# Performance work log

Hardware: AMD Instinct MI355X
Metric: run time of the kernel (lower is better)

The kernel has to match this reference:

```python
"""Hybrid decoder layer (Hymba-style parallel head groups) with DeepNorm post-normalisation.

Per layer i (post-norm, alpha = (2*DEPTH)**0.25):
  h <- LN_a(alpha*h + 0.5*SwiGLU_1(h))                 macaron half-step FFN
  u  = h @ W_in                                         single combined projection, columns split by head group
  att = MoBA block-sparse causal attention (16 heads) with shared T5 relative-position bias
  rw  = RWKV-7 time mixing (16 heads, 64x64 matrix state per head)
  h <- LN_b(alpha*h + concat(att, rw) @ W_out)
  h <- LN_c(alpha*h + 0.5*SwiGLU_2(h))                 macaron half-step FFN
  h <- LN_d(alpha*h + sigmoid(h @ W_g + b_g) * (p[i] @ W_p))   per-layer input embedding

Inputs: x (BATCH, SEQ, D_MODEL), p (DEPTH, BATCH, SEQ, 256), per-layer parameters stacked on a
leading DEPTH axis, one relative-bias table (32, 16) shared by all layers.
Output: (BATCH, SEQ, D_MODEL).
"""
import math
import jax
import jax.numpy as jnp
from jax import lax

D_MODEL = 2048
BATCH = 2
SEQ = 4096
DEPTH = 1

HEAD_DIM = 64
ATT_HEADS = 16
RWKV_HEADS = 16
ATT_WIDTH = ATT_HEADS * HEAD_DIM
RWKV_WIDTH = RWKV_HEADS * HEAD_DIM
MIX_WIDTH = ATT_WIDTH + RWKV_WIDTH
MOBA_BLOCK = 256
MOBA_TOPK = 3
Q_CHUNK = 128
REL_BUCKETS = 32
REL_MAX_DIST = 128
DECAY_LORA = 64
AAA_LORA = 64
GATE_LORA = 160
RWKV_COLS = 3 * RWKV_WIDTH + DECAY_LORA + AAA_LORA + GATE_LORA
IN_COLS = 3 * ATT_WIDTH + RWKV_COLS
D_FF = 5632
PLE_DIM = 256
LN_EPS = 1e-5
GN_EPS = 64e-5
NEG = -1e30
DEEPNORM_ALPHA = (2 * DEPTH) ** 0.25
DEEPNORM_BETA = (8 * DEPTH) ** -0.25


def layer_norm(x, g, b):
    xf = x.astype(jnp.float32)
    mu = xf.mean(-1, keepdims=True)
    var = jnp.square(xf - mu).mean(-1, keepdims=True)
    return (xf - mu) * lax.rsqrt(var + LN_EPS) * g + b


def swiglu(x, w_gate, w_up, w_down):
    return (jax.nn.silu(x @ w_gate) * (x @ w_up)) @ w_down


def rel_bucket(dist):
    max_exact = REL_BUCKETS // 2
    n = jnp.maximum(dist, 0)
    nf = jnp.maximum(n, 1).astype(jnp.float32)
    large = max_exact + (jnp.log(nf / max_exact) / math.log(REL_MAX_DIST / max_exact)
                         * (REL_BUCKETS - max_exact)).astype(jnp.int32)
    large = jnp.minimum(large, REL_BUCKETS - 1)
    return jnp.where(n < max_exact, n, large)


def moba_attention(q, k, v, rel_bias):
    B, H, S, Dh = q.shape
    nb = -(-S // MOBA_BLOCK)
    pad = nb * MOBA_BLOCK - S
    kp = jnp.pad(k, ((0, 0), (0, 0), (0, pad), (0, 0)))
    vp = jnp.pad(v, ((0, 0), (0, 0), (0, pad), (0, 0)))
    k_blk = kp.reshape(B, H, nb, MOBA_BLOCK, Dh)
    v_blk = vp.reshape(B, H, nb, MOBA_BLOCK, Dh)
    k_mean = k_blk.mean(axis=3)
    topk = min(MOBA_TOPK, nb)
    bias_hb = rel_bias.T.astype(jnp.float32)
    head_idx = jnp.arange(H)[None, :, None, None, None]
    offs = jnp.arange(MOBA_BLOCK)
    scale = Dh ** -0.5
    gather = jax.vmap(jax.vmap(lambda blocks, idx: blocks[idx]))

    def chunk(c):
        q0 = c * Q_CHUNK
        qc = lax.dynamic_slice_in_dim(q, q0, Q_CHUNK, axis=2)
        q_pos = q0 + jnp.arange(Q_CHUNK)
        own = q0 // MOBA_BLOCK
        gate = jnp.einsum('bhqd,bhnd->bhqn', qc, k_mean)
        gate = jnp.where(jnp.arange(nb) < own, gate, -jnp.inf)
        _, sel = lax.top_k(gate, topk)
        sel_ok = jnp.arange(topk) < own
        ks = gather(k_blk, sel)
        vs = gather(v_blk, sel)
        s_sel = jnp.einsum('bhqd,bhqnld->bhqnl', qc, ks) * scale
        k_pos_sel = sel[..., None] * MOBA_BLOCK + offs
        b_sel = bias_hb[head_idx, rel_bucket(q_pos[None, None, :, None, None] - k_pos_sel)]
        s_sel = jnp.where(sel_ok[:, None], s_sel + b_sel, NEG)
        k_own = lax.dynamic_slice_in_dim(kp, own * MOBA_BLOCK, MOBA_BLOCK, axis=2)
        v_own = lax.dynamic_slice_in_dim(vp, own * MOBA_BLOCK, MOBA_BLOCK, axis=2)
        dist_own = q_pos[:, None] - (own * MOBA_BLOCK + offs)[None, :]
        s_own = jnp.einsum('bhqd,bhld->bhql', qc, k_own) * scale
        s_own = jnp.where(dist_own >= 0, s_own + bias_hb[:, rel_bucket(dist_own)], NEG)
        n_sel = topk * MOBA_BLOCK
        logits = jnp.concatenate([s_sel.reshape(B, H, Q_CHUNK, n_sel), s_own], axis=-1)
        probs = jax.nn.softmax(logits, axis=-1)
        p_sel = probs[..., :n_sel].reshape(B, H, Q_CHUNK, topk, MOBA_BLOCK)
        p_own = probs[..., n_sel:]
        return (jnp.einsum('bhqnl,bhqnld->bhqd', p_sel, vs)
                + jnp.einsum('bhql,bhld->bhqd', p_own, v_own))

    outs = lax.map(chunk, jnp.arange(S // Q_CHUNK))
    return outs.transpose(1, 2, 0, 3, 4).reshape(B, H, S, Dh)


def rwkv7_time_mix(u, shift_mix, w0, w2, a0, a2, g2, k_k, k_a, r_k, gn_g, gn_b):
    u = u.astype(jnp.float32)
    B, S, _ = u.shape
    H, N, C = RWKV_HEADS, HEAD_DIM, RWKV_WIDTH
    prev = jnp.pad(u, ((0, 0), (1, 0), (0, 0)))[:, :-1]
    u = u + (prev - u) * shift_mix
    r = u[..., 0:C]
    k = u[..., C:2 * C]
    v = u[..., 2 * C:3 * C]
    wd = u[..., 3 * C:3 * C + DECAY_LORA]
    ad = u[..., 3 * C + DECAY_LORA:3 * C + DECAY_LORA + AAA_LORA]
    gd = u[..., 3 * C + DECAY_LORA + AAA_LORA:]
    w_log = -jax.nn.softplus(-(w0 + jnp.tanh(wd) @ w2)) - 0.5
    decay = jnp.exp(-jnp.exp(w_log))
    a = jax.nn.sigmoid(a0 + ad @ a2)
    g = jax.nn.sigmoid(gd) @ g2
    kk = (k * k_k).reshape(B, S, H, N)
    kk = kk / jnp.maximum(jnp.linalg.norm(kk, axis=-1, keepdims=True), 1e-12)
    k = k * (1.0 + (a - 1.0) * k_a)
    hd = lambda t: t.reshape(B, S, H, N)
    r_h, k_h, v_h, w_h, a_h = hd(r), hd(k), hd(v), hd(decay), hd(a)

    def step(state, inp):
        r_t, w_t, k_t, v_t, aa_t, bb_t = inp
        sa = jnp.einsum('bhij,bhj->bhi', state, aa_t)
        state = (state * w_t[:, :, None, :] + sa[..., None] * bb_t[:, :, None, :]
                 + v_t[..., None] * k_t[:, :, None, :])
        return state, jnp.einsum('bhij,bhj->bhi', state, r_t)

    xs = tuple(t.transpose(1, 0, 2, 3) for t in (r_h, w_h, k_h, v_h, -kk, kk * a_h))
    _, ys = lax.scan(step, jnp.zeros((B, H, N, N), jnp.float32), xs)
    y = ys.transpose(1, 0, 2, 3)
    mu = y.mean(-1, keepdims=True)
    var = jnp.square(y - mu).mean(-1, keepdims=True)
    y = ((y - mu) * lax.rsqrt(var + GN_EPS)).reshape(B, S, C) * gn_g + gn_b
    bonus = (r_h * k_h * r_k).sum(-1, keepdims=True) * v_h
    return (y + bonus.reshape(B, S, C)) * g


def setup_inputs(seed: int = 0) -> dict:
    key = jax.random.key(seed)
    ks = iter(jax.random.split(key, 40))
    nrm = lambda shape, s: jax.random.normal(next(ks), shape, jnp.float32) * s
    gain = lambda shape: 1.0 + nrm(shape, 0.02)
    L = DEPTH
    col_scale = jnp.concatenate([
        jnp.ones((2 * ATT_WIDTH,), jnp.float32),
        jnp.full((ATT_WIDTH,), DEEPNORM_BETA, jnp.float32),
        jnp.ones((2 * RWKV_WIDTH,), jnp.float32),
        jnp.full((RWKV_WIDTH,), DEEPNORM_BETA, jnp.float32),
        jnp.ones((DECAY_LORA + AAA_LORA + GATE_LORA,), jnp.float32)])
    return {
        "x": nrm((BATCH, SEQ, D_MODEL), 1.0),
        "p": nrm((DEPTH, BATCH, SEQ, PLE_DIM), 1.0),
        "ffn1_w_gate": nrm((L, D_MODEL, D_FF), D_MODEL ** -0.5),
        "ffn1_w_up": nrm((L, D_MODEL, D_FF), D_MODEL ** -0.5),
        "ffn1_w_down": nrm((L, D_FF, D_MODEL), DEEPNORM_BETA * D_FF ** -0.5),
        "ln1_g": gain((L, D_MODEL)),
        "ln1_b": nrm((L, D_MODEL), 0.02),
        "w_in": nrm((L, D_MODEL, IN_COLS), D_MODEL ** -0.5) * col_scale,
        "rel_bias": nrm((REL_BUCKETS, ATT_HEADS), 0.5),
        "shift_mix": jax.random.uniform(next(ks), (L, RWKV_COLS), jnp.float32),
        "decay_w0": jax.random.uniform(next(ks), (L, RWKV_WIDTH), jnp.float32, -6.0, 1.0),
        "decay_w2": nrm((L, DECAY_LORA, RWKV_WIDTH), 0.5 * DECAY_LORA ** -0.5),
        "a_a0": nrm((L, RWKV_WIDTH), 0.1),
        "a_a2": nrm((L, AAA_LORA, RWKV_WIDTH), 0.5 * AAA_LORA ** -0.5),
        "gate_g2": nrm((L, GATE_LORA, RWKV_WIDTH), GATE_LORA ** -0.5),
        "k_k": 0.85 + nrm((L, RWKV_WIDTH), 0.05),
        "k_a": 1.0 + nrm((L, RWKV_WIDTH), 0.05),
        "r_k": nrm((L, RWKV_HEADS, HEAD_DIM), 0.1),
        "gn_g": gain((L, RWKV_WIDTH)),
        "gn_b": nrm((L, RWKV_WIDTH), 0.02),
        "w_out": nrm((L, MIX_WIDTH, D_MODEL), DEEPNORM_BETA * MIX_WIDTH ** -0.5),
        "ln2_g": gain((L, D_MODEL)),
        "ln2_b": nrm((L, D_MODEL), 0.02),
        "ffn2_w_gate": nrm((L, D_MODEL, D_FF), D_MODEL ** -0.5),
        "ffn2_w_up": nrm((L, D_MODEL, D_FF), D_MODEL ** -0.5),
        "ffn2_w_down": nrm((L, D_FF, D_MODEL), DEEPNORM_BETA * D_FF ** -0.5),
        "ln3_g": gain((L, D_MODEL)),
        "ln3_b": nrm((L, D_MODEL), 0.02),
        "ple_w_up": nrm((L, PLE_DIM, D_MODEL), DEEPNORM_BETA * PLE_DIM ** -0.5),
        "ple_w_gate": nrm((L, D_MODEL, D_MODEL), D_MODEL ** -0.5),
        "ple_b_gate": nrm((L, D_MODEL), 0.02),
        "ln4_g": gain((L, D_MODEL)),
        "ln4_b": nrm((L, D_MODEL), 0.02),
    }


def reference(x, p, ffn1_w_gate, ffn1_w_up, ffn1_w_down, ln1_g, ln1_b, w_in, rel_bias,
              shift_mix, decay_w0, decay_w2, a_a0, a_a2, gate_g2, k_k, k_a, r_k, gn_g, gn_b,
              w_out, ln2_g, ln2_b, ffn2_w_gate, ffn2_w_up, ffn2_w_down, ln3_g, ln3_b,
              ple_w_up, ple_w_gate, ple_b_gate, ln4_g, ln4_b):
    B, S, _ = x.shape
    h = x.astype(jnp.float32)
    alpha = DEEPNORM_ALPHA
    for i in range(DEPTH):
        h = layer_norm(alpha * h + 0.5 * swiglu(h, ffn1_w_gate[i], ffn1_w_up[i], ffn1_w_down[i]),
                       ln1_g[i], ln1_b[i])
        u = (h @ w_in[i]).astype(jnp.float32)
        heads = lambda t: t.reshape(B, S, ATT_HEADS, HEAD_DIM).transpose(0, 2, 1, 3)
        q = heads(u[..., 0:ATT_WIDTH])
        k = heads(u[..., ATT_WIDTH:2 * ATT_WIDTH])
        v = heads(u[..., 2 * ATT_WIDTH:3 * ATT_WIDTH])
        att = moba_attention(q, k, v, rel_bias)
        att = att.transpose(0, 2, 1, 3).reshape(B, S, ATT_WIDTH)
        rw = rwkv7_time_mix(u[..., 3 * ATT_WIDTH:], shift_mix[i], decay_w0[i], decay_w2[i],
                            a_a0[i], a_a2[i], gate_g2[i], k_k[i], k_a[i], r_k[i], gn_g[i], gn_b[i])
        mix = jnp.concatenate([att, rw], axis=-1) @ w_out[i]
        h = layer_norm(alpha * h + mix, ln2_g[i], ln2_b[i])
        h = layer_norm(alpha * h + 0.5 * swiglu(h, ffn2_w_gate[i], ffn2_w_up[i], ffn2_w_down[i]),
                       ln3_g[i], ln3_b[i])
        e = p[i].astype(jnp.float32) @ ple_w_up[i]
        gate = jax.nn.sigmoid(h @ ple_w_gate[i] + ple_b_gate[i])
        h = layer_norm(alpha * h + gate * e, ln4_g[i], ln4_b[i])
    return h.astype(x.dtype)
```

## Files before the change

kernel.hip:

```cpp
#include <hip/hip_runtime.h>
#include <cstdio>
#include <cstdint>
namespace pg8 {
#define PG8_LAS __attribute__((address_space(3)))
typedef unsigned short bf16_t;
typedef short bf16x8 __attribute__((ext_vector_type(8)));
typedef float f32x4 __attribute__((ext_vector_type(4)));
typedef unsigned u32x4 __attribute__((ext_vector_type(4)));
constexpr int BM = 256, BK = 64, HALF = 128, HTB = HALF * BK * 2  , STAGE_BYTES = 8 * HTB, NXCD = 8, WGM = 8;

__host__ __device__ __forceinline__ int lds_byte(int r, int c) { const int st = (r >> 4) * 2 + (c >> 5), rr = r & 15, cc = c & 31, ob = rr * 64 + cc * 2; return st * 1024 + (ob ^ (((ob >> 9) & 1) << 5)); }
__host__ __device__ __forceinline__ void stage_rc(int b, int& R, int& C) { const int st = b / 1024, sb = b % 1024, swz = sb ^ (((sb >> 9) & 1) << 5); R = (st >> 1) * 16 + swz / 64; C = (st & 1) * 32 + (swz % 64) / 2; }
__host__ __device__ __forceinline__ int perm32(int rho) { const int n = rho >> 4, i = rho & 15; return 8 * (i >> 2) + 4 * n + (i & 3); }

struct Unit { int pm, pn; };
struct Gemm { const bf16_t* A; const bf16_t* Bt; int M, N, K; };

struct StaticOrder {
    int nM, nN, nwg, G, c;
    __host__ __device__ void init(int M, int N, int G_, int c_) { nM = M / BM; nN = N / BM; nwg = nM * nN; G = G_; c = c_; }
    __host__ __device__ bool next(int i, Unit& u) const {
        const long L = (long)i * G + c; if (L >= nwg) return false;
        int wgid = (int)L; { const int q = nwg / NXCD, r = nwg % NXCD, xcd = wgid % NXCD, off = wgid / NXCD; wgid = (xcd < r ? xcd * (q + 1) : r * (q + 1) + (xcd - r) * q) + off; }
        const int nig = WGM * nN, gid = wgid / nig, fm = gid * WGM, gsz = (nM - fm) < WGM ? (nM - fm) : WGM;
        u.pm = fm + ((wgid % nig) % gsz); u.pn = (wgid % nig) / gsz; return true;
    }
    __device__ __forceinline__ void a_ready(const Unit&) const {}
    __device__ __forceinline__ void done(const Unit&) const {}
};

__device__ __forceinline__ unsigned cvt_pk_bf16(float lo, float hi) { unsigned r; asm volatile("v_cvt_pk_bf16_f32 %0, %1, %2" : "=v"(r) : "v"(lo), "v"(hi)); return r; }
typedef float f32x2 __attribute__((ext_vector_type(2)));
__device__ __forceinline__ f32x2 gelu_pk(f32x2 v) {
    const f32x2 av = __builtin_elementwise_abs(v), d = av * 0.2316418882f + 1.0f;
    f32x2 t; t.x = __builtin_amdgcn_rcpf(d.x); t.y = __builtin_amdgcn_rcpf(d.y);
    f32x2 q = t * 0.5307027145f + (-0.7265760135f); q = q * t + 0.7107068705f; q = q * t + (-0.142248368f); q = q * t + 0.127414796f; q = q * t;
    const f32x2 s = (v * v) * (-0.72134752044f);
    f32x2 e; e.x = __builtin_amdgcn_exp2f(s.x); e.y = __builtin_amdgcn_exp2f(s.y);
    const f32x2 m = v * (q * e), r = v - m;
    f32x2 o; o.x = v.x < 0.f ? m.x : r.x; o.y = v.y < 0.f ? m.y : r.y; return o;
}

template <int ACT  > struct EpiBf16 {
    static constexpr bool PERM = true, AFTER_DRAIN = false; static_assert(ACT == 0 || ACT == 1, "EpiBf16: ACT is 0 (none) or 1 (gelu_pk)");
    bf16_t* O; int ldc; const float* bias; int split_cols; size_t split_stride; float scale0;
    __device__ __forceinline__ void operator()(const f32x4 (&acc)[2][2][4][2], const Unit& u, int wr, int wc, int fr, int fq) const {
        const int row0 = u.pm * BM + wr * 64 + fr; int colt = u.pn * BM; bf16_t* base = O;
        float sc = 1.f; if (split_cols) { const int t = colt / split_cols; base += (size_t)t * split_stride; colt -= t * split_cols; if (t == 0) sc = scale0; }
        const int col0 = colt + wc * 32 + 8 * fq, bcol0 = u.pn * BM + wc * 32 + 8 * fq;
        f32x4 bv[2][2];
#pragma unroll
        for (int bj = 0; bj < 2; ++bj)
#pragma unroll
            for (int n = 0; n < 2; ++n) bv[bj][n] = bias ? *(const f32x4*)(bias + bcol0 + bj * HALF + 4 * n) : (f32x4){0.f, 0.f, 0.f, 0.f};
#pragma unroll
        for (int ai = 0; ai < 2; ++ai)
#pragma unroll
            for (int m = 0; m < 4; ++m) { bf16_t* rowp = base + (size_t)(row0 + ai * HALF + m * 16) * ldc + col0;
#pragma unroll
                for (int bj = 0; bj < 2; ++bj) { f32x4 v0 = acc[ai][bj][m][0] + bv[bj][0], v1 = acc[ai][bj][m][1] + bv[bj][1];
                    if (ACT == 1) { f32x2 a = gelu_pk((f32x2){v0[0], v0[1]}), b = gelu_pk((f32x2){v0[2], v0[3]}), c = gelu_pk((f32x2){v1[0], v1[1]}), d = gelu_pk((f32x2){v1[2], v1[3]});
                        v0 = (f32x4){a.x, a.y, b.x, b.y}; v1 = (f32x4){c.x, c.y, d.x, d.y}; }
                    v0 = v0 * sc; v1 = v1 * sc; u32x4 w; w.x = cvt_pk_bf16(v0[0], v0[1]); w.y = cvt_pk_bf16(v0[2], v0[3]); w.z = cvt_pk_bf16(v1[0], v1[1]); w.w = cvt_pk_bf16(v1[2], v1[3]);
                    *(u32x4*)(rowp + bj * HALF) = w; } }
    }
};
__device__ __forceinline__ float sigmoid_f(float x) { return __builtin_amdgcn_rcpf(1.0f + __builtin_amdgcn_exp2f(-1.4426950408889634f * x)); }
struct EpiSwiGLU {
    static constexpr bool PERM = true, AFTER_DRAIN = false;
    bf16_t* O; int ldc;
    __device__ __forceinline__ void operator()(const f32x4 (&acc)[2][2][4][2], const Unit& u, int wr, int wc, int fr, int fq) const {
        const int row0 = u.pm * BM + wr * 64 + fr; const int col0 = u.pn * HALF + wc * 32 + 8 * fq;
#pragma unroll
        for (int ai = 0; ai < 2; ++ai)
#pragma unroll
            for (int m = 0; m < 4; ++m) { bf16_t* rowp = O + (size_t)(row0 + ai * HALF + m * 16) * ldc + col0;
                const f32x4 g0 = acc[ai][0][m][0], g1 = acc[ai][0][m][1], u0 = acc[ai][1][m][0], u1 = acc[ai][1][m][1];
                f32x4 h0, h1;
#pragma unroll
                for (int i = 0; i < 4; ++i) { h0[i] = g0[i] * sigmoid_f(g0[i]) * u0[i]; h1[i] = g1[i] * sigmoid_f(g1[i]) * u1[i]; }
                u32x4 w; w.x = cvt_pk_bf16(h0[0], h0[1]); w.y = cvt_pk_bf16(h0[2], h0[3]); w.z = cvt_pk_bf16(h1[0], h1[1]); w.w = cvt_pk_bf16(h1[2], h1[3]);
                *(u32x4*)rowp = w; }
    }
};
struct EpiResid {
    static constexpr bool PERM = false, AFTER_DRAIN = false;
    const float* base; float* out; int ldc; float alpha, s;
    __device__ __forceinline__ void operator()(const f32x4 (&acc)[2][2][4][2], const Unit& u, int wr, int wc, int fr, int fq) const {
        const int col0 = u.pn * BM + wc * 32 + 4 * fq;
#pragma unroll
        for (int ai = 0; ai < 2; ++ai)
#pragma unroll
            for (int m = 0; m < 4; ++m) { const size_t off = (size_t)(u.pm * BM + ai * HALF + wr * 64 + m * 16 + fr) * ldc + col0;
#pragma unroll
                for (int bj = 0; bj < 2; ++bj)
#pragma unroll
                    for (int n = 0; n < 2; ++n) { const f32x4 bs = *(const f32x4*)(base + off + bj * HALF + n * 16);
                        *(f32x4*)(out + off + bj * HALF + n * 16) = bs * alpha + acc[ai][bj][m][n] * s; }
                if (m & 1) asm volatile("" ::: "memory"); }
    }
};
struct EpiPle {
    static constexpr bool PERM = false, AFTER_DRAIN = false;
    const float* base; float* out; const bf16_t* e; const float* bias; int ldc; float alpha;
    __device__ __forceinline__ void operator()(const f32x4 (&acc)[2][2][4][2], const Unit& u, int wr, int wc, int fr, int fq) const {
        typedef unsigned u32x2v __attribute__((ext_vector_type(2)));
        const int col0 = u.pn * BM + wc * 32 + 4 * fq;
        f32x4 bv[2][2];
#pragma unroll
        for (int bj = 0; bj < 2; ++bj)
#pragma unroll
            for (int n = 0; n < 2; ++n) bv[bj][n] = *(const f32x4*)(bias + col0 + bj * HALF + n * 16);
#pragma unroll
        for (int ai = 0; ai < 2; ++ai)
#pragma unroll
            for (int m = 0; m < 4; ++m) { const size_t off = (size_t)(u.pm * BM + ai * HALF + wr * 64 + m * 16 + fr) * ldc + col0;
#pragma unroll
                for (int bj = 0; bj < 2; ++bj)
#pragma unroll
                    for (int n = 0; n < 2; ++n) { const f32x4 bs = *(const f32x4*)(base + off + bj * HALF + n * 16);
                        const u32x2v ew = *(const u32x2v*)(e + off + bj * HALF + n * 16);
                        f32x4 ev; ev[0] = __uint_as_float(ew.x << 16); ev[1] = __uint_as_float(ew.x & 0xffff0000u); ev[2] = __uint_as_float(ew.y << 16); ev[3] = __uint_as_float(ew.y & 0xffff0000u);
                        const f32x4 a = acc[ai][bj][m][n] + bv[bj][n]; f32x4 o;
#pragma unroll
                        for (int i = 0; i < 4; ++i) o[i] = bs[i] * alpha + sigmoid_f(a[i]) * ev[i];
                        *(f32x4*)(out + off + bj * HALF + n * 16) = o; }
                if (m & 1) asm volatile("" ::: "memory"); }
    }
};
template <class Epi, class Sched, bool ALIGN_EPI = false, bool SP2 = false>
__device__ __forceinline__ void gemm_phase(PG8_LAS unsigned char* lds, const Gemm g, const Sched& S, const Epi& E) {
    const int tid = threadIdx.x, wid = __builtin_amdgcn_readfirstlane(tid >> 6), lane = tid & 63, wr = wid >> 2, wc = wid & 3, fr = lane & 15, fq = lane >> 4;
    const int K = g.K, nt = K / BK;
    unsigned voffA[2], voffB[2];
#pragma unroll
    for (int i = 0; i < 2; ++i) { int R, C; stage_rc(tid * 16 + i * 8192, R, C); const int Rb = Epi::PERM ? ((R & ~31) + perm32(R & 31)) : R;
        voffA[i] = (unsigned)(R * K + C) * 2u; voffB[i] = (unsigned)(Rb * K + C) * 2u; }
    const size_t kstep = (size_t)(BK * 2);
    const size_t hstep = (size_t)HALF * K * 2;
    const size_t tstep = 2 * hstep;
    const unsigned ldsw = (unsigned)wid * 1024u;
    const int aoff = lds_byte(wr * 64 + fr, fq * 8), boff = lds_byte(wc * 32 + fr, fq * 8);
#define PG8_SA(b, h) (((b) * 2 + (h)) * HTB)
#define PG8_SB(b, h) ((4 + (b) * 2 + (h)) * HTB)
#define PG8_STAGE(bufoff, gbase, voff) do { _Pragma("unroll") for (int _i = 0; _i < 2; ++_i) \
        __builtin_amdgcn_global_load_lds((const unsigned*)((const char*)(gbase) + (voff)[_i]), (PG8_LAS unsigned*)(lds + (bufoff) + ldsw + _i * 8192), 16, 0, 0); } while (0)
#define PG8_LDA(dst, b, h) do { _Pragma("unroll") for (int m = 0; m < 4; ++m) _Pragma("unroll") for (int k = 0; k < 2; ++k) dst[m][k] = *(const PG8_LAS bf16x8*)(lds + PG8_SA(b, h) + aoff + m * 2048 + k * 1024); } while (0)
#define PG8_LDB(dst, b, h) do { _Pragma("unroll") for (int n = 0; n < 2; ++n) _Pragma("unroll") for (int k = 0; k < 2; ++k) dst[n][k] = *(const PG8_LAS bf16x8*)(lds + PG8_SB(b, h) + boff + n * 2048 + k * 1024); } while (0)
#define PG8_MMA(ai, bj, At, Bt) do { __builtin_amdgcn_s_setprio(1); _Pragma("unroll") for (int m = 0; m < 4; ++m) _Pragma("unroll") for (int n = 0; n < 2; ++n) _Pragma("unroll") for (int k = 0; k < 2; ++k) \
        acc[ai][bj][m][n] = __builtin_amdgcn_mfma_f32_16x16x32_bf16(Bt[n][k], At[m][k], acc[ai][bj][m][n], 0, 0, 0); __builtin_amdgcn_s_setprio(0); } while (0)
#define PG8_WAIT_V(n) asm volatile("s_waitcnt vmcnt(" #n ")" ::: "memory")
#define PG8_WAIT_L(n) asm volatile("s_waitcnt lgkmcnt(" #n ")" ::: "memory")
#define PG8_BAR __builtin_amdgcn_s_barrier()
#define PG8_SCHED __builtin_amdgcn_sched_barrier(0)
    Unit cur, nxt; int ui = 0;
    if (!S.next(0, cur)) return;
    f32x4 acc[2][2][4][2];
#pragma unroll
    for (int a = 0; a < 2; ++a)
#pragma unroll
        for (int b = 0; b < 2; ++b)
#pragma unroll
            for (int m = 0; m < 4; ++m)
#pragma unroll
                for (int n = 0; n < 2; ++n) acc[a][b][m][n] = (f32x4){0.f, 0.f, 0.f, 0.f};
    bf16x8 At[4][2], B0[2][2], B1[2][2];
    const char* cA = (const char*)g.A + (size_t)cur.pm * tstep; const char* cB = (const char*)g.Bt + (size_t)cur.pn * tstep;
    S.a_ready(cur);
    if constexpr (SP2) {
        PG8_STAGE(PG8_SB(0, 0), cB, voffB); PG8_STAGE(PG8_SB(0, 1), cB + hstep, voffB); PG8_STAGE(PG8_SA(0, 0), cA, voffA); PG8_STAGE(PG8_SA(0, 1), cA + hstep, voffA);
        if (wr == 1) PG8_BAR;
        PG8_WAIT_V(2); PG8_BAR;
        PG8_STAGE(PG8_SB(1, 0), cB + kstep, voffB); PG8_STAGE(PG8_SA(1, 0), cA + kstep, voffA); PG8_STAGE(PG8_SB(1, 1), cB + hstep + kstep, voffB);
        PG8_WAIT_V(6); PG8_BAR;
    } else {
        PG8_STAGE(PG8_SB(0, 0), cB, voffB); PG8_STAGE(PG8_SA(0, 0), cA, voffA); PG8_STAGE(PG8_SB(0, 1), cB + hstep, voffB); PG8_STAGE(PG8_SA(0, 1), cA + hstep, voffA);
        if (wr == 1) PG8_BAR;
        PG8_WAIT_V(4); PG8_BAR;
        PG8_STAGE(PG8_SB(1, 0), cB + kstep, voffB); PG8_STAGE(PG8_SA(1, 0), cA + kstep, voffA); PG8_STAGE(PG8_SB(1, 1), cB + hstep + kstep, voffB);
        PG8_WAIT_V(6); PG8_BAR;
    }
    for (;;) {
        const bool has_next = S.next(ui + 1, nxt);
        const char* nA = has_next ? (const char*)g.A + (size_t)nxt.pm * tstep : cA; const char* nB = has_next ? (const char*)g.Bt + (size_t)nxt.pn * tstep : cB;
        for (int t = 0; t < nt; t += 2) {
            const bool last = (t == nt - 2);
            const char* a1 = cA + (size_t)(t + 1) * kstep;
            const char* a2 = last ? nA : cA + (size_t)(t + 2) * kstep; const char* b2 = last ? nB : cB + (size_t)(t + 2) * kstep;
            const char* a3 = a2 + kstep; const char* b3 = b2 + kstep;
            if (last && has_next) S.a_ready(nxt);
            if constexpr (SP2) {
            PG8_LDB(B0, 0, 0); PG8_LDB(B1, 0, 1); PG8_SCHED; PG8_LDA(At, 0, 0); PG8_STAGE(PG8_SA(1, 1), a1 + hstep, voffA);
            PG8_WAIT_V(8); PG8_WAIT_L(0); PG8_BAR; PG8_MMA(0, 0, At, B0); PG8_MMA(0, 1, At, B1); PG8_BAR; PG8_SCHED;
            PG8_LDA(At, 0, 1); PG8_STAGE(PG8_SB(0, 0), b2, voffB); PG8_STAGE(PG8_SB(0, 1), b2 + hstep, voffB); PG8_STAGE(PG8_SA(0, 0), a2, voffA);
            PG8_WAIT_V(8); PG8_WAIT_L(0); PG8_BAR; PG8_MMA(1, 0, At, B0); PG8_MMA(1, 1, At, B1); PG8_BAR; PG8_SCHED;
            PG8_LDB(B0, 1, 0); PG8_LDB(B1, 1, 1); PG8_SCHED; PG8_LDA(At, 1, 0); PG8_STAGE(PG8_SA(0, 1), a2 + hstep, voffA);
            PG8_WAIT_V(8); PG8_WAIT_L(0); PG8_BAR; PG8_MMA(0, 0, At, B0); PG8_MMA(0, 1, At, B1); PG8_BAR; PG8_SCHED;
            PG8_LDA(At, 1, 1); PG8_STAGE(PG8_SB(1, 0), b3, voffB); PG8_STAGE(PG8_SB(1, 1), b3 + hstep, voffB); PG8_STAGE(PG8_SA(1, 0), a3, voffA);
            PG8_WAIT_V(8); PG8_WAIT_L(0); PG8_BAR; PG8_MMA(1, 0, At, B0); PG8_MMA(1, 1, At, B1); PG8_BAR; PG8_SCHED;
            } else {
            PG8_LDB(B0, 0, 0); PG8_SCHED; PG8_LDA(At, 0, 0); PG8_STAGE(PG8_SA(1, 1), a1 + hstep, voffA);
            PG8_WAIT_L(8); PG8_BAR; PG8_WAIT_L(0); PG8_MMA(0, 0, At, B0); PG8_BAR; PG8_SCHED;
            PG8_LDB(B1, 0, 1); PG8_STAGE(PG8_SB(0, 0), b2, voffB);
            PG8_BAR; PG8_WAIT_L(0); PG8_MMA(0, 1, At, B1); PG8_BAR;
            PG8_LDA(At, 0, 1); PG8_STAGE(PG8_SA(0, 0), a2, voffA);
            PG8_BAR; PG8_WAIT_L(0); PG8_MMA(1, 0, At, B0); PG8_BAR; PG8_SCHED;
            PG8_STAGE(PG8_SB(0, 1), b2 + hstep, voffB);
            PG8_WAIT_V(6); PG8_BAR; PG8_MMA(1, 1, At, B1); PG8_BAR;
            PG8_LDB(B0, 1, 0); PG8_SCHED; PG8_LDA(At, 1, 0); PG8_STAGE(PG8_SA(0, 1), a2 + hstep, voffA);
            PG8_WAIT_L(8); PG8_BAR; PG8_WAIT_L(0); PG8_MMA(0, 0, At, B0); PG8_BAR; PG8_SCHED;
            PG8_LDB(B1, 1, 1); PG8_STAGE(PG8_SB(1, 0), b3, voffB);
            PG8_BAR; PG8_WAIT_L(0); PG8_MMA(0, 1, At, B1); PG8_BAR;
            PG8_LDA(At, 1, 1); PG8_STAGE(PG8_SA(1, 0), a3, voffA);
            PG8_BAR; PG8_WAIT_L(0); PG8_MMA(1, 0, At, B0); PG8_BAR; PG8_SCHED;
            PG8_STAGE(PG8_SB(1, 1), b3 + hstep, voffB);
            PG8_WAIT_V(6); PG8_BAR; PG8_MMA(1, 1, At, B1); PG8_BAR;
            }
        }
        if constexpr (ALIGN_EPI) { if (wr == 0) PG8_BAR; }
        if constexpr (!Epi::AFTER_DRAIN) { E(acc, cur, wr, wc, fr, fq); S.done(cur); }
        if (!has_next) break;
#pragma unroll
        for (int a = 0; a < 2; ++a)
#pragma unroll
            for (int b = 0; b < 2; ++b)
#pragma unroll
                for (int m = 0; m < 4; ++m)
#pragma unroll
                    for (int n = 0; n < 2; ++n) acc[a][b][m][n] = (f32x4){0.f, 0.f, 0.f, 0.f};
        cur = nxt; cA = nA; cB = nB; ++ui;
        if constexpr (ALIGN_EPI) { if (wr == 1) PG8_BAR; }
    }
    PG8_WAIT_V(0);
    if constexpr (!ALIGN_EPI) { if (wr == 0) PG8_BAR; }
    PG8_BAR;
    if constexpr (Epi::AFTER_DRAIN) { E.fused(acc, cur, wr, wc, fr, fq, lds, wid, lane); S.done(cur); }
#undef PG8_SA
#undef PG8_SB
#undef PG8_STAGE
#undef PG8_LDA
#undef PG8_LDB
#undef PG8_MMA
#undef PG8_WAIT_V
#undef PG8_WAIT_L
#undef PG8_BAR
#undef PG8_SCHED
}
}

constexpr int NWAVES = 8, NT = NWAVES * 64;
constexpr int BATCH = 2, SEQ = 4096, DM = 2048, M = BATCH * SEQ;
constexpr int DFF = 5632, NGU = 2 * DFF;
constexpr int INC = 6432, INP = 6656;
constexpr int AW = 1024, RW = 1024, NH = 16, HD = 64;
constexpr int PLE = 256;
constexpr int UQ = 0, UK = 1024, UV = 2048, UR = 3072;
constexpr float LN_EPS = 1e-5f, GN_EPS = 64e-5f;
constexpr float ALPHA = 1.189207115002721f;
constexpr float LOG2E = 1.4426950408889634f;

constexpr size_t MiB = 1u << 20;
constexpr size_t WS_CTL = 0, CTL_ZERO_BYTES = 1 * MiB;
constexpr size_t WS_WGU = 2 * MiB;
constexpr size_t WS_WD = 46 * MiB;
constexpr size_t WS_WIN = 68 * MiB;
constexpr size_t WS_WOUT = 94 * MiB;
constexpr size_t WS_WPG = 102 * MiB;
constexpr size_t WS_WPU = 110 * MiB;
constexpr size_t WS_SMALL = 111 * MiB;
constexpr size_t WS_XB = 112 * MiB;
constexpr size_t WS_BIG = 144 * MiB;
constexpr size_t WS_MIX = 248 * MiB;
constexpr size_t WS_SCAN = 280 * MiB;
constexpr size_t WS_PB = 392 * MiB;
constexpr size_t WS_END = 396 * MiB;
constexpr size_t SM_W2T = 0, SM_A2T = 131072, SM_G2T = 262144, SM_KMEAN = 655360;
constexpr size_t WS_BONUS = 1 * MiB;
static_assert(SM_G2T + 1024 * 192 * 2 <= SM_KMEAN && SM_KMEAN + 2 * 16 * 16 * 64 * 2 <= MiB, "small map");
constexpr int CW_TMO = 0, CW_BAR = 4096, CW_QUEUE = 8192;

constexpr int RING_BYTES = 131072;
constexpr int LDSCTL_OFF = RING_BYTES, MISC_OFF = LDSCTL_OFF + 320;
constexpr int LDS_BYTES = 147456;

#define GAS __attribute__((address_space(1)))
#define LAS __attribute__((address_space(3)))
typedef unsigned short bf16;
typedef unsigned v4u __attribute__((ext_vector_type(4)));
typedef unsigned v2u __attribute__((ext_vector_type(2)));
typedef float f32x4 __attribute__((ext_vector_type(4)));
typedef float f32x16 __attribute__((ext_vector_type(16)));
typedef short bf16x8 __attribute__((ext_vector_type(8)));
typedef short s16x4 __attribute__((ext_vector_type(4)));
typedef GAS unsigned gu32;
#define RLX_AGENT __ATOMIC_RELAXED, __HIP_MEMORY_SCOPE_AGENT
#define LDS_WAIT() asm volatile("s_waitcnt lgkmcnt(0)" ::: "memory")
#define VM_WAIT() asm volatile("s_waitcnt vmcnt(0)" ::: "memory")
__device__ __forceinline__ unsigned f2bf(float f) { unsigned u = __builtin_bit_cast(unsigned, f); return (u + 0x7fffu + ((u >> 16) & 1u)) >> 16; }
__device__ __forceinline__ unsigned pk2(float lo, float hi) { return f2bf(lo) | (f2bf(hi) << 16); }
__device__ __forceinline__ float bf2f(unsigned short b) { return __uint_as_float((unsigned)b << 16); }
__device__ __forceinline__ float bflo(unsigned w) { return __uint_as_float(w << 16); }
__device__ __forceinline__ float bfhi(unsigned w) { return __uint_as_float(w & 0xffff0000u); }

#define XB_TMO      128
#define XB_XCNT(j)  (256  + 64 * (j))
#define XB_XSUB(j)  (1280 + 64 * (j))
#define XB_XGEN(j)  (2304 + 64 * (j))
#define XB_TOP      3328
#define XB_TOPGEN   3392
#define XCD_BAR_WORDS 3456
#define XB_SPIN_CAP (1u << 18)
__device__ __forceinline__ unsigned xb_ld(unsigned* p)              { return __hip_atomic_load(p, __ATOMIC_RELAXED, __HIP_MEMORY_SCOPE_AGENT); }
__device__ __forceinline__ unsigned xb_add(unsigned* p, unsigned v) { return __hip_atomic_fetch_add(p, v, __ATOMIC_RELAXED, __HIP_MEMORY_SCOPE_AGENT); }
__device__ __forceinline__ unsigned xb_xcc_id() { return (unsigned)__builtin_amdgcn_s_getreg((3 << 11) | 20) & 0xFu; }
#define XB_SPIN(cond, bar) do { unsigned _sp = 0; while (cond) { __builtin_amdgcn_s_sleep(1); \
    if ((++_sp & 255u) == 0u) { if (xb_ld(&(bar)[XB_TMO])) break; if (_sp > XB_SPIN_CAP) { atomicAdd(&(bar)[XB_TMO], 1u); break; } } } } while (0)
struct XcdBarrier { unsigned* bar; unsigned x; volatile LAS unsigned* st; };
__device__ __forceinline__ XcdBarrier xcd_barrier_post(unsigned* bar, volatile LAS unsigned* st) {
    XcdBarrier b; b.bar = bar; b.x = xb_xcc_id(); b.st = st;
    if (threadIdx.x == 0) (void)xb_add(&bar[XB_XCNT(b.x)], 1u);
    return b;
}
__device__ __forceinline__ void xcd_barrier_complete(unsigned* bar, unsigned x, unsigned& nloc, unsigned& nx) {
    const unsigned G = gridDim.x * gridDim.y * gridDim.z;
    unsigned sum, cnt, mine, sp = 0u;
    for (;;) {
        sum = 0u; cnt = 0u; mine = 0u;
#pragma unroll
        for (unsigned j = 0; j < 16; ++j) { const unsigned c = xb_ld(&bar[XB_XCNT(j)]); sum += c; cnt += (c > 0u) ? 1u : 0u; mine = (j == x) ? c : mine; }
        if (sum == G) break;
        __builtin_amdgcn_s_sleep(1);
        if ((++sp & 255u) == 0u) { if (xb_ld(&bar[XB_TMO])) break; if (sp > XB_SPIN_CAP) { atomicAdd(&bar[XB_TMO], 1u); break; } }
    }
    nloc = mine > 0u ? mine : 1u; nx = cnt > 0u ? cnt : 1u;
}
__device__ __forceinline__ void xcd_barrier(const XcdBarrier& b) {
    asm volatile("s_waitcnt vmcnt(0)" ::: "memory");
    __syncthreads();
    if (threadIdx.x == 0) {
        unsigned* bar = b.bar;
        __builtin_amdgcn_s_waitcnt(0);
        unsigned nloc = b.st[0], nx = b.st[1];
        if (nloc == 0u) { xcd_barrier_complete(bar, b.x, nloc, nx); b.st[0] = nloc; b.st[1] = nx; }
        const unsigned old = xb_add(&bar[XB_XSUB(b.x)], 1u);
        const unsigned gen = old / nloc;
        if (old + 1u == (gen + 1u) * nloc) {
            __builtin_amdgcn_fence(__ATOMIC_RELEASE, "agent");
            asm volatile("s_waitcnt vmcnt(0)" ::: "memory");
            const unsigned og = xb_add(&bar[XB_TOP], 1u);
            const unsigned tg = og / nx;
            if (og + 1u == (tg + 1u) * nx) xb_add(&bar[XB_TOPGEN], 1u);
            else XB_SPIN(xb_ld(&bar[XB_TOPGEN]) == tg, bar);
            __builtin_amdgcn_fence(__ATOMIC_ACQUIRE, "agent");
            xb_add(&bar[XB_XGEN(b.x)], 1u);
            asm volatile("s_waitcnt vmcnt(0)" ::: "memory");
        } else {
            XB_SPIN(xb_ld(&bar[XB_XGEN(b.x)]) == gen, bar);
            __builtin_amdgcn_fence(__ATOMIC_ACQUIRE, "agent");
            asm volatile("s_waitcnt vmcnt(0)" ::: "memory");
        }
    }
    __syncthreads();
}

struct Args { const float* in[33]; float* out; unsigned char* ws; int ph_lo, ph_hi; };
struct Frame {
    LAS unsigned char* lds;
    int tid, lane, wave, G, bid;
    const float* const* in;
    float* hz;
    unsigned char* ws;
};
__device__ __forceinline__ float wave_sum(float v) {
#pragma unroll
    for (int o = 1; o < 64; o <<= 1) v += __shfl_xor(v, o);
    return v;
}

__device__ __forceinline__ void transpose_item(const float* W, int Kvalid, int N, bf16* WT, int ldo, int orow0, LAS float* scr, int k0, int n0, int lane) {
    f32x4 v[8];
#pragma unroll
    for (int i = 0; i < 8; ++i) { const int kk = (lane >> 3) + 8 * i; v[i] = (f32x4){0.f, 0.f, 0.f, 0.f}; if (k0 + kk < Kvalid) v[i] = *(const GAS f32x4*)(W + (size_t)(k0 + kk) * N + n0 + 4 * (lane & 7)); }
#pragma unroll
    for (int i = 0; i < 8; ++i) { const int kk = (lane >> 3) + 8 * i; LAS float* d = scr + kk * 33 + 4 * (lane & 7); d[0] = v[i][0]; d[1] = v[i][1]; d[2] = v[i][2]; d[3] = v[i][3]; }
    LDS_WAIT(); asm volatile("" ::: "memory");
    const int c = lane & 7;
#pragma unroll
    for (int j = 0; j < 4; ++j) { const int n = (lane >> 3) + 8 * j; const LAS float* s = scr + (8 * c) * 33 + n;
        v4u o; o.x = pk2(s[0 * 33], s[1 * 33]); o.y = pk2(s[2 * 33], s[3 * 33]); o.z = pk2(s[4 * 33], s[5 * 33]); o.w = pk2(s[6 * 33], s[7 * 33]);
        *(GAS v4u*)(WT + (size_t)(orow0 + n) * ldo + k0 + 8 * c) = o; }
    LDS_WAIT(); asm volatile("" ::: "memory");
}
__device__ __forceinline__ void transpose_job(Frame& F, const float* W, int Kvalid, int Kpad, int N, bf16* WT, int ldo, int mode, int& base) {
    LAS float* scr = (LAS float*)(F.lds + F.wave * 16384);
    const int gw = F.bid * NWAVES + F.wave, NGW = F.G * NWAVES;
    const int nblk = N / 32, items = (Kpad / 64) * nblk;
    int first = (gw - base % NGW + NGW) % NGW;
    for (int it = first; it < items; it += NGW) {
        const int kb = it / nblk, nb = it % nblk, n0 = 32 * nb;
        const int orow0 = (mode == 0) ? n0 : ((n0 >> 7) * 256 + (mode == 2 ? 128 : 0) + (n0 & 127));
        transpose_item(W, Kvalid, N, WT, ldo, orow0, scr, 64 * kb, n0, F.lane);
    }
    base += items;
}
__device__ __forceinline__ void convert_bf16(Frame& F, const float* src, bf16* dst, size_t n) {
    const size_t gt = (size_t)F.bid * NT + F.tid, NGT = (size_t)F.G * NT, n8 = n / 8;
    for (size_t i = gt; i < n8; i += 4 * NGT) { f32x4 a[4], b[4];
#pragma unroll
        for (int u = 0; u < 4; ++u) if (i + u * NGT < n8) { a[u] = *(const GAS f32x4*)(src + (i + u * NGT) * 8); b[u] = *(const GAS f32x4*)(src + (i + u * NGT) * 8 + 4); }
#pragma unroll
        for (int u = 0; u < 4; ++u) if (i + u * NGT < n8) { v4u o; o.x = pk2(a[u][0], a[u][1]); o.y = pk2(a[u][2], a[u][3]); o.z = pk2(b[u][0], b[u][1]); o.w = pk2(b[u][2], b[u][3]); *(GAS v4u*)(dst + (i + u * NGT) * 8) = o; } }
}
__device__ __forceinline__ void ffn_weights(Frame& F, int gi, int ui, int di, int& base) {
    transpose_job(F, F.in[gi], DM, DM, DFF, (bf16*)(F.ws + WS_WGU), DM, 1, base);
    transpose_job(F, F.in[ui], DM, DM, DFF, (bf16*)(F.ws + WS_WGU), DM, 2, base);
    transpose_job(F, F.in[di], DFF, DFF, DM, (bf16*)(F.ws + WS_WD), DFF, 0, base);
}

template <bool WRITE_BF16>
__device__ __forceinline__ void ln_phase(Frame& F, float* hz, const float* g, const float* b, bf16* hb) {
    const int gw = F.bid * NWAVES + F.wave, NGW = F.G * NWAVES;
    f32x4 gv[8], bv[8];
#pragma unroll
    for (int j = 0; j < 8; ++j) { gv[j] = *(const GAS f32x4*)(g + F.lane * 4 + 256 * j); bv[j] = *(const GAS f32x4*)(b + F.lane * 4 + 256 * j); }
    for (int m = gw; m < M; m += NGW) {
        GAS f32x4* xr = (GAS f32x4*)(hz + (size_t)m * DM) + F.lane;
        f32x4 v[8]; float s = 0.f;
#pragma unroll
        for (int j = 0; j < 8; ++j) { v[j] = xr[64 * j]; s += (v[j][0] + v[j][1]) + (v[j][2] + v[j][3]); }
        const float mean = wave_sum(s) * (1.f / DM); float s2 = 0.f;
#pragma unroll
        for (int j = 0; j < 8; ++j) { v[j] = v[j] - mean; s2 += (v[j][0] * v[j][0] + v[j][1] * v[j][1]) + (v[j][2] * v[j][2] + v[j][3] * v[j][3]); }
        const float rstd = 1.f / sqrtf(wave_sum(s2) * (1.f / DM) + LN_EPS);
#pragma unroll
        for (int j = 0; j < 8; ++j) { v[j] = v[j] * rstd * gv[j] + bv[j]; xr[64 * j] = v[j]; }
        if (WRITE_BF16) { GAS v2u* o8 = (GAS v2u*)(hb + (size_t)m * DM) + F.lane;
#pragma unroll
            for (int j = 0; j < 8; ++j) { v2u w; w.x = pk2(v[j][0], v[j][1]); w.y = pk2(v[j][2], v[j][3]); o8[64 * j] = w; } }
    }
}

__device__ __forceinline__ int crow(int r, int hi) { return (r & 3) + 8 * (r >> 2) + 4 * hi; }
__device__ __forceinline__ float red32(float v) {
#pragma unroll
    for (int o = 1; o < 32; o <<= 1) v += __shfl_xor(v, o);
    return v;
}
__device__ __forceinline__ void kmean_tasks(Frame& F) {
    const bf16* ub = (const bf16*)(F.ws + WS_BIG); bf16* km = (bf16*)(F.ws + WS_SMALL + SM_KMEAN);
    const int gw = F.bid * NWAVES + F.wave, NGW = F.G * NWAVES;
    for (int task = gw; task < BATCH * 16 * NH; task += NGW) {
        const int b = task >> 8, blk = (task >> 4) & 15, h = task & 15;
        const bf16* p = ub + (size_t)(b * SEQ + blk * 256) * INP + UK + h * HD + F.lane;
        float s0 = 0.f, s1 = 0.f, s2 = 0.f, s3 = 0.f;
#pragma unroll 4
        for (int i = 0; i < 256; i += 4) { s0 += bf2f(p[(size_t)i * INP]); s1 += bf2f(p[(size_t)(i + 1) * INP]); s2 += bf2f(p[(size_t)(i + 2) * INP]); s3 += bf2f(p[(size_t)(i + 3) * INP]); }
        km[((b * NH + h) * 16 + blk) * HD + F.lane] = (bf16)f2bf(((s0 + s1) + (s2 + s3)) * (1.f / 256.f));
    }
}
__device__ __forceinline__ void shifted4(const bf16* ucol  , bool first_is_seq_start, float mix, float (&o)[4]) {
    float pv = first_is_seq_start ? 0.f : bf2f(*(ucol - INP));
#pragma unroll
    for (int i = 0; i < 4; ++i) { const float c = bf2f(ucol[(size_t)i * INP]); o[i] = c + (pv - c) * mix; pv = c; }
}
constexpr int PA_W = 0, PA_A = 4608, PA_G = 9216, PA_PITCH = 144, PG_PITCH = 400;
__device__ __forceinline__ void prep_tile(Frame& F, int tile) {
    const bf16* ub = (const bf16*)(F.ws + WS_BIG);
    const int m0 = tile * 32;
    const float* shift_mix = F.in[9];
    LAS unsigned char* L = F.lds;
    for (int idx = F.tid; idx < 32 * 288; idx += NT) {
        const int t = idx / 288, k = idx - t * 288, m = m0 + t;
        const bf16* up = ub + (size_t)m * INP + UR + 3072 + k;
        const float cur = bf2f(*up), prev = ((m & (SEQ - 1)) == 0) ? 0.f : bf2f(*(up - INP));
        const float us = cur + (prev - cur) * shift_mix[3072 + k];
        if (k < 64) { const float e2 = __expf(2.f * us); *(LAS bf16*)(L + PA_W + t * PA_PITCH + k * 2) = (bf16)f2bf(1.f - 2.f / (e2 + 1.f)); }
        else if (k < 128) *(LAS bf16*)(L + PA_A + t * PA_PITCH + (k - 64) * 2) = (bf16)f2bf(us);
        else *(LAS bf16*)(L + PA_G + t * PG_PITCH + (k - 128) * 2) = (bf16)f2bf(1.f / (1.f + __expf(-us)));
    }
    for (int idx = F.tid; idx < 32 * 32; idx += NT) *(LAS bf16*)(L + PA_G + (idx >> 5) * PG_PITCH + (160 + (idx & 31)) * 2) = 0;
    __syncthreads();
    const bf16* w2t = (const bf16*)(F.ws + WS_SMALL + SM_W2T); const bf16* a2t = (const bf16*)(F.ws + WS_SMALL + SM_A2T); const bf16* g2t = (const bf16*)(F.ws + WS_SMALL + SM_G2T);
    const float *w0 = F.in[10], *a0 = F.in[12], *k_k = F.in[15], *k_a = F.in[16], *r_k = F.in[17];
    bf16* SR = (bf16*)(F.ws + WS_SCAN); bf16* SE = SR + (size_t)M * RW; bf16* SKP = SE + (size_t)M * RW; bf16* SV = SKP + (size_t)M * RW;
    bf16* SKK = SV + (size_t)M * RW; bf16* SBB = SKK + (size_t)M * RW; bf16* SGG = SBB + (size_t)M * RW;
    float* bonus = (float*)(F.ws + WS_BONUS);
    const int r32 = F.lane & 31, hi = F.lane >> 5;
    const bool seq0 = (m0 & (SEQ - 1)) == 0;
    for (int hp = 0; hp < 2; ++hp) {
        const int head = 2 * F.wave + hp;
        float n2[16], bon[16];
#pragma unroll
        for (int r = 0; r < 16; ++r) { n2[r] = 0.f; bon[r] = 0.f; }
        for (int nt = 0; nt < 2; ++nt) {
            const int c = head * 64 + 32 * nt + r32;
            f32x16 accA = {};
#pragma unroll
            for (int ks = 0; ks < 4; ++ks) { const bf16x8 af = *(const LAS bf16x8*)(L + PA_A + r32 * PA_PITCH + (16 * ks + 8 * hi) * 2); const bf16x8 bfr = *(const GAS bf16x8*)(a2t + c * 64 + 16 * ks + 8 * hi);
                accA = __builtin_amdgcn_mfma_f32_32x32x16_bf16(af, bfr, accA, 0, 0, 0); }
            const float a0c = a0[c], kkc = k_k[c], kac = k_a[c], rkc = r_k[c], mixr = shift_mix[c], mixk = shift_mix[1024 + c];
#pragma unroll
            for (int g = 0; g < 4; ++g) { const int tb = 8 * g + 4 * hi; float rr[4], kr[4];
                shifted4(ub + (size_t)(m0 + tb) * INP + UR + c, seq0 && tb == 0, mixr, rr);
                shifted4(ub + (size_t)(m0 + tb) * INP + UR + 1024 + c, seq0 && tb == 0, mixk, kr);
#pragma unroll
                for (int i = 0; i < 4; ++i) { const int r = 4 * g + i; const float a = 1.f / (1.f + __expf(-(a0c + accA[r])));
                    const float kq = kr[i] * kkc; n2[r] += kq * kq; bon[r] += rr[i] * kr[i] * (1.f + (a - 1.f) * kac) * rkc; } }
        }
        float inv[16];
#pragma unroll
        for (int r = 0; r < 16; ++r) { const float s = red32(n2[r]); inv[r] = 1.f / fmaxf(sqrtf(s), 1e-12f); bon[r] = red32(bon[r]); }
        if (r32 == 0) {
#pragma unroll
            for (int r = 0; r < 16; ++r) bonus[(size_t)(m0 + crow(r, hi)) * NH + head] = bon[r]; }
        for (int nt = 0; nt < 2; ++nt) {
            const int c = head * 64 + 32 * nt + r32;
            f32x16 accA = {}, accW = {}, accG = {};
#pragma unroll
            for (int ks = 0; ks < 4; ++ks) { const bf16x8 af = *(const LAS bf16x8*)(L + PA_A + r32 * PA_PITCH + (16 * ks + 8 * hi) * 2); const bf16x8 bfr = *(const GAS bf16x8*)(a2t + c * 64 + 16 * ks + 8 * hi);
                accA = __builtin_amdgcn_mfma_f32_32x32x16_bf16(af, bfr, accA, 0, 0, 0);
                const bf16x8 wf = *(const LAS bf16x8*)(L + PA_W + r32 * PA_PITCH + (16 * ks + 8 * hi) * 2); const bf16x8 bw = *(const GAS bf16x8*)(w2t + c * 64 + 16 * ks + 8 * hi);
                accW = __builtin_amdgcn_mfma_f32_32x32x16_bf16(wf, bw, accW, 0, 0, 0); }
#pragma unroll
            for (int ks = 0; ks < 12; ++ks) { const bf16x8 gf = *(const LAS bf16x8*)(L + PA_G + r32 * PG_PITCH + (16 * ks + 8 * hi) * 2); const bf16x8 bg = *(const GAS bf16x8*)(g2t + c * 192 + 16 * ks + 8 * hi);
                accG = __builtin_amdgcn_mfma_f32_32x32x16_bf16(gf, bg, accG, 0, 0, 0); }
            const float a0c = a0[c], w0c = w0[c], kkc = k_k[c], kac = k_a[c], mixr = shift_mix[c], mixk = shift_mix[1024 + c], mixv = shift_mix[2048 + c];
#pragma unroll
            for (int g = 0; g < 4; ++g) { const int tb = 8 * g + 4 * hi; float rr[4], kr[4], vr[4];
                shifted4(ub + (size_t)(m0 + tb) * INP + UR + c, seq0 && tb == 0, mixr, rr);
                shifted4(ub + (size_t)(m0 + tb) * INP + UR + 1024 + c, seq0 && tb == 0, mixk, kr);
                shifted4(ub + (size_t)(m0 + tb) * INP + UR + 2048 + c, seq0 && tb == 0, mixv, vr);
#pragma unroll
                for (int i = 0; i < 4; ++i) { const int r = 4 * g + i; const size_t o = (size_t)(m0 + tb + i) * RW + c;
                    const float a = 1.f / (1.f + __expf(-(a0c + accA[r])));
                    const float x = -(w0c + accW[r]);
                    const float sp = fmaxf(x, 0.f) + __logf(1.f + __expf(-fabsf(x)));
                    const float e = __expf(-sp - 0.5f);
                    const float kk = kr[i] * kkc * inv[r], kp = kr[i] * (1.f + (a - 1.f) * kac);
                    SR[o] = (bf16)f2bf(rr[i]); SE[o] = (bf16)f2bf(e); SKP[o] = (bf16)f2bf(kp); SV[o] = (bf16)f2bf(vr[i]);
                    SKK[o] = (bf16)f2bf(kk); SBB[o] = (bf16)f2bf(kk * a); SGG[o] = (bf16)f2bf(accG[r]); } }
        }
    }
    __syncthreads();
}

#define DPP_ADD(x, ctrl) ((x) + __builtin_bit_cast(float, __builtin_amdgcn_update_dpp(0, __builtin_bit_cast(int, (x)), (ctrl), 0xF, 0xF, true)))
constexpr int SC_T = 32, SC_ARR = SC_T * 256, SC_V = 5 * SC_ARR, SC_BUF = SC_V + SC_T * 64;
struct ScanIn { f32x4 r, w, k, q, b; float v; };
__device__ __forceinline__ void scan_task(Frame& F, int task) {
    const int bh = task >> 2, quarter = task & 3, b = bh >> 4, h = bh & 15;
    const bf16* SR = (const bf16*)(F.ws + WS_SCAN);
    float* Y = (float*)(F.ws + WS_XB);
    LAS unsigned char* L = F.lds;
    const size_t mb = (size_t)b * SEQ;
    if (F.tid >= 256) {
        const int lt = F.tid - 256, pi = lt & 31, ts = lt >> 5;
        const int vt = lt >> 3, vp = lt & 7;
        unsigned reg[5][4], vreg;
        const GAS unsigned* gsrc[5];
#pragma unroll
        for (int a = 0; a < 5; ++a) { const int arr = (a < 3) ? a : a + 1;
            gsrc[a] = (const GAS unsigned*)(SR + (size_t)arr * M * RW + mb * RW + h * HD) + pi; }
        const GAS unsigned* vsrc = (const GAS unsigned*)(SR + (size_t)3 * M * RW + mb * RW + h * HD + 16 * quarter) + vp;
#define SC_LOAD(c) do { _Pragma("unroll") for (int a = 0; a < 5; ++a) _Pragma("unroll") for (int q = 0; q < 4; ++q) reg[a][q] = gsrc[a][(size_t)((c) * SC_T + ts + 8 * q) * (RW / 2)]; \
        vreg = vsrc[(size_t)((c) * SC_T + vt) * (RW / 2)]; } while (0)
#define SC_WRITE(bufo) do { _Pragma("unroll") for (int a = 0; a < 5; ++a) _Pragma("unroll") for (int q = 0; q < 4; ++q) { float lo = bflo(reg[a][q]), hi_ = bfhi(reg[a][q]); \
            if (a == 1) { lo = __expf(-lo); hi_ = __expf(-hi_); } \
            typedef float f32x2w __attribute__((ext_vector_type(2))); *(LAS f32x2w*)(L + (bufo) + a * SC_ARR + (ts + 8 * q) * 256 + pi * 8) = (f32x2w){lo, hi_}; } \
        { typedef float f32x2w __attribute__((ext_vector_type(2))); *(LAS f32x2w*)(L + (bufo) + SC_V + vt * 64 + vp * 8) = (f32x2w){bflo(vreg), bfhi(vreg)}; } } while (0)
        SC_LOAD(0); SC_WRITE(0); SC_LOAD(1);
        __syncthreads();
        for (int c = 0; c < SEQ / SC_T; ++c) {
            if (c + 1 < SEQ / SC_T) { SC_WRITE(((c + 1) & 1) * SC_BUF); if (c + 2 < SEQ / SC_T) SC_LOAD(c + 2); }
            __syncthreads();
        }
#undef SC_LOAD
#undef SC_WRITE
    } else {
        const int il = F.tid >> 4, jg = F.tid & 15;
        float S0 = 0.f, S1 = 0.f, S2 = 0.f, S3 = 0.f, yq = 0.f, ykeep = 0.f;
        float* yp = Y + mb * RW + h * HD + 16 * quarter + il;
#define SC_LD(X, tt) do { X.r = *(const LAS f32x4*)(B + 0 * SC_ARR + (tt) * 256 + jg * 16); X.w = *(const LAS f32x4*)(B + 1 * SC_ARR + (tt) * 256 + jg * 16); \
        X.k = *(const LAS f32x4*)(B + 2 * SC_ARR + (tt) * 256 + jg * 16); X.q = *(const LAS f32x4*)(B + 3 * SC_ARR + (tt) * 256 + jg * 16); \
        X.b = *(const LAS f32x4*)(B + 4 * SC_ARR + (tt) * 256 + jg * 16); X.v = *(const LAS float*)(B + SC_V + (tt) * 64 + il * 4); } while (0)
#define SC_STEP(X, tt) do { \
        float sp = (S0 * X.q[0] + S1 * X.q[1]) + (S2 * X.q[2] + S3 * X.q[3]); \
        const float vk0 = X.v * X.k[0], vk1 = X.v * X.k[1], vk2 = X.v * X.k[2], vk3 = X.v * X.k[3]; \
        sp = DPP_ADD(sp, 0xB1); yq = DPP_ADD(yq, 0xB1); sp = DPP_ADD(sp, 0x4E); yq = DPP_ADD(yq, 0x4E); \
        sp = DPP_ADD(sp, 0x141); yq = DPP_ADD(yq, 0x141); sp = DPP_ADD(sp, 0x140); yq = DPP_ADD(yq, 0x140); \
        ykeep = (jg == (((tt) + 15) & 15)) ? yq : ykeep;                       \
        if ((((tt) & 15) == 0) && (c > 0 || (tt) > 0)) yp[(size_t)(c * SC_T + (tt) - 16 + jg) * RW] = ykeep; \
        S0 = S0 * X.w[0] + (vk0 - sp * X.b[0]); S1 = S1 * X.w[1] + (vk1 - sp * X.b[1]); S2 = S2 * X.w[2] + (vk2 - sp * X.b[2]); S3 = S3 * X.w[3] + (vk3 - sp * X.b[3]); \
        yq = (S0 * X.r[0] + S1 * X.r[1]) + (S2 * X.r[2] + S3 * X.r[3]); } while (0)
        __syncthreads();
        for (int c = 0; c < SEQ / SC_T; ++c) {
            const LAS unsigned char* B = L + (c & 1) * SC_BUF;
            ScanIn A, Bn;
            SC_LD(A, 0);
#pragma unroll
            for (int tt = 0; tt < SC_T; tt += 2) {
                SC_LD(Bn, tt + 1); __builtin_amdgcn_sched_barrier(0);
                SC_STEP(A, tt); __builtin_amdgcn_sched_barrier(0);
                if (tt + 2 < SC_T) SC_LD(A, tt + 2);
                __builtin_amdgcn_sched_barrier(0);
                SC_STEP(Bn, tt + 1); __builtin_amdgcn_sched_barrier(0);
            }
            __syncthreads();
        }
        yq = DPP_ADD(yq, 0xB1); yq = DPP_ADD(yq, 0x4E); yq = DPP_ADD(yq, 0x141); yq = DPP_ADD(yq, 0x140);
        ykeep = (jg == 15) ? yq : ykeep;
        yp[(size_t)(SEQ - 16 + jg) * RW] = ykeep;
#undef SC_LD
#undef SC_STEP
    }
    __syncthreads();
}
__device__ __forceinline__ void rw_finalize(Frame& F) {
    const int gw = F.bid * NWAVES + F.wave, NGW = F.G * NWAVES;
    const float* Y = (const float*)(F.ws + WS_XB); const bf16* SV = (const bf16*)(F.ws + WS_SCAN) + (size_t)3 * M * RW; const bf16* SGG = (const bf16*)(F.ws + WS_SCAN) + (size_t)6 * M * RW;
    const float* bonus = (const float*)(F.ws + WS_BONUS); bf16* mix = (bf16*)(F.ws + WS_MIX);
    const float *gn_g = F.in[18], *gn_b = F.in[19];
    for (int m = gw; m < M; m += NGW) {
        for (int h = 0; h < NH; ++h) { const int c = h * HD + F.lane; const size_t o = (size_t)m * RW + c;
            const float y = Y[o]; const float mu = wave_sum(y) * (1.f / HD); const float d = y - mu; const float var = wave_sum(d * d) * (1.f / HD);
            const float yn = d * (1.f / sqrtf(var + GN_EPS)) * gn_g[c] + gn_b[c];
            const float val = (yn + bonus[(size_t)m * NH + h] * bf2f(SV[o])) * bf2f(SGG[o]);
            mix[(size_t)m * DM + AW + c] = (bf16)f2bf(val); }
    }
}

constexpr int AT_K = 0, AT_V = 16384, AT_WS = 32768, AT_GATE = 34816, AT_TAB = 51200, AT_OST = 52224, AT_BYTES = AT_OST + 8 * 4096;
__device__ __forceinline__ int rel_bucket_i(int d) {
    if (d < 16) return d;
    return 16 + (d >= 19) + (d >= 21) + (d >= 24) + (d >= 27) + (d >= 31) + (d >= 35) + (d >= 40) + (d >= 46) + (d >= 52) + (d >= 59) + (d >= 67) + (d >= 77) + (d >= 87) + (d >= 99) + (d >= 113);
}
__device__ __forceinline__ s16x4 vtr(const LAS unsigned char* p) { typedef short v4i16_t __attribute__((ext_vector_type(4))); return __builtin_bit_cast(s16x4, __builtin_amdgcn_ds_read_tr16_b64_v4i16((LAS v4i16_t*)p)); }
__device__ __forceinline__ unsigned cvtpk(float lo, float hi) { typedef float f2 __attribute__((ext_vector_type(2))); typedef __bf16 b2 __attribute__((ext_vector_type(2))); f2 v = {lo, hi}; b2 b = __builtin_convertvector(v, b2); return __builtin_bit_cast(unsigned, b); }
__device__ __forceinline__ float swapmax(float m) { auto rr = __builtin_amdgcn_permlane32_swap(__float_as_uint(m), __float_as_uint(m), false, false); return fmaxf(__uint_as_float(rr[0]), __uint_as_float(rr[1])); }
__device__ __forceinline__ float swapsum(float m) { auto rr = __builtin_amdgcn_permlane32_swap(__float_as_uint(m), __float_as_uint(m), false, false); return __uint_as_float(rr[0]) + __uint_as_float(rr[1]); }

__device__ __forceinline__ void attn_unit(Frame& F, int b, int h, int qb) {
    const bf16* ub = (const bf16*)(F.ws + WS_BIG); const bf16* km = (const bf16*)(F.ws + WS_SMALL + SM_KMEAN); bf16* mix = (bf16*)(F.ws + WS_MIX);
    const float* rel_bias = F.in[8];
    LAS unsigned char* L = F.lds;
    const int lane = F.lane, wid = F.wave, r32 = lane & 31, hi = lane >> 5;
    const size_t mb = (size_t)b * SEQ;
    const int q0 = qb * 256;
    LAS float* tab = (LAS float*)(L + AT_TAB);
    LAS float* wsf = (LAS float*)(L + AT_WS) + wid * 64;
    constexpr float C2 = 0.125f * LOG2E;
    if (F.tid < 129) tab[F.tid] = rel_bias[rel_bucket_i(F.tid) * NH + h] * LOG2E;
    bf16x8 qr[4];
    { const bf16* Qw = ub + (mb + q0 + wid * 32 + r32) * INP + UQ + h * HD;
#pragma unroll
      for (int d0 = 0; d0 < 4; ++d0) qr[d0] = *(const GAS bf16x8*)(Qw + d0 * 16 + hi * 8); }
    unsigned sel = 0u;
    if (qb > 0) {
        f32x16 g = {};
        const bf16* kmp = km + ((size_t)(b * NH + h) * 16 + (r32 & 15)) * HD;
#pragma unroll
        for (int d0 = 0; d0 < 4; ++d0) { const bf16x8 kf = *(const GAS bf16x8*)(kmp + d0 * 16 + hi * 8); g = __builtin_amdgcn_mfma_f32_32x32x16_bf16(kf, qr[d0], g, 0, 0, 0); }
        LAS float* gs = (LAS float*)(L + AT_GATE) + wid * 512;
#pragma unroll
        for (int r = 0; r < 8; ++r) gs[r32 * 16 + crow(r, hi)] = g[r];
        LDS_WAIT(); asm volatile("" ::: "memory");
        float gv[16];
#pragma unroll
        for (int i = 0; i < 4; ++i) { const f32x4 t = *(const LAS f32x4*)(gs + r32 * 16 + 4 * i); gv[4 * i] = t[0]; gv[4 * i + 1] = t[1]; gv[4 * i + 2] = t[2]; gv[4 * i + 3] = t[3]; }
#pragma unroll
        for (int pass = 0; pass < 3; ++pass) { float best = -INFINITY; int bi = -1;
#pragma unroll
            for (int n = 0; n < 16; ++n) { const bool ok = (n < qb) && !((sel >> n) & 1u) && (gv[n] > best); if (ok) { best = gv[n]; bi = n; } }
            if (bi >= 0) sel |= 1u << bi; }
    }
    const bf16* ksrc = ub + (mb + lane) * INP + UK + h * HD + wid * 8;
    const bf16* vsrc = ub + (mb + 16 * (wid & 3) + (lane >> 2)) * INP + UV + h * HD + (wid >> 2) * 32 + (lane & 3) * 8;
    const int stoff = wid * 1024 + lane * 16;
    const int NTILE = 4 * (qb + 1);
    v4u kreg, vreg;
    kreg = *(const GAS v4u*)(ksrc); vreg = *(const GAS v4u*)(vsrc);
    __syncthreads();
    *(LAS v4u*)(L + AT_K + stoff) = kreg; *(LAS v4u*)(L + AT_V + stoff) = vreg;
    __syncthreads();
    float mrun = -INFINITY, lrun = 0.f; f32x16 o[2]; o[0] = f32x16{}; o[1] = f32x16{};
    const float c31 = tab[128];
    for (int jt = 0; jt < NTILE; ++jt) {
        const int cur = jt & 1;
        if (jt + 1 < NTILE) { kreg = *(const GAS v4u*)(ksrc + (size_t)(jt + 1) * 64 * INP); vreg = *(const GAS v4u*)(vsrc + (size_t)(jt + 1) * 64 * INP); }
        const int n = jt >> 2;
        const int dbase = 256 * (qb - n) + 32 * wid - 64 * (jt & 3);
        const bool lane_ok = (n == qb) || ((sel >> n) & 1u);
        const bool wave_live = (dbase + 31 >= 0) && __any(lane_ok);
        if (wave_live) {
            f32x16 p0 = {}, p1 = {};
            const LAS unsigned char* kb = L + AT_K + cur * 8192 + hi * 1024 + r32 * 16;
#pragma unroll
            for (int d0 = 0; d0 < 4; ++d0) { const bf16x8 b0 = *(const LAS bf16x8*)(kb + d0 * 2048); const bf16x8 b1 = *(const LAS bf16x8*)(kb + d0 * 2048 + 512);
                p0 = __builtin_amdgcn_mfma_f32_32x32x16_bf16(b0, qr[d0], p0, 0, 0, 0); p1 = __builtin_amdgcn_mfma_f32_32x32x16_bf16(b1, qr[d0], p1, 0, 0, 0); }
            const bool far = (dbase - 63 >= 128);
            const int dl = dbase + r32;
            if (far) {
#pragma unroll
                for (int r = 0; r < 16; ++r) { p0[r] = lane_ok ? p0[r] * C2 + c31 : -INFINITY; p1[r] = lane_ok ? p1[r] * C2 + c31 : -INFINITY; }
            } else {
#pragma unroll
                for (int r = 0; r < 16; ++r) { const int d0_ = dl - crow(r, hi), d1_ = d0_ - 32;
                    const float b0 = tab[min(max(d0_, 0), 128)], b1 = tab[min(max(d1_, 0), 128)];
                    p0[r] = (lane_ok && d0_ >= 0) ? p0[r] * C2 + b0 : -INFINITY; p1[r] = (lane_ok && d1_ >= 0) ? p1[r] * C2 + b1 : -INFINITY; }
            }
            float rm = fmaxf(p0[0], p1[0]);
#pragma unroll
            for (int r = 1; r < 16; ++r) rm = fmaxf(rm, fmaxf(p0[r], p1[r]));
            rm = swapmax(rm);
            const float mnew = fmaxf(mrun, rm);
            const float msafe = (mnew == -INFINITY) ? 0.f : mnew;
            const float alpha = __builtin_amdgcn_exp2f(mrun - msafe);
            mrun = mnew;
            float ps = 0.f;
#pragma unroll
            for (int r = 0; r < 16; ++r) { p0[r] = __builtin_amdgcn_exp2f(p0[r] - msafe); p1[r] = __builtin_amdgcn_exp2f(p1[r] - msafe); ps += p0[r] + p1[r]; }
            lrun = lrun * alpha + ps;
            if (__any(alpha != 1.f)) {
                if (hi == 0) wsf[r32] = alpha;
                LDS_WAIT(); asm volatile("" ::: "memory");
#pragma unroll
                for (int r = 0; r < 16; ++r) { const float f = wsf[crow(r, hi)]; o[0][r] *= f; o[1][r] *= f; }
                asm volatile("" ::: "memory");
            }
            v4u pw[4];
            pw[0] = (v4u){cvtpk(p0[0], p0[1]), cvtpk(p0[2], p0[3]), cvtpk(p0[4], p0[5]), cvtpk(p0[6], p0[7])};
            pw[1] = (v4u){cvtpk(p0[8], p0[9]), cvtpk(p0[10], p0[11]), cvtpk(p0[12], p0[13]), cvtpk(p0[14], p0[15])};
            pw[2] = (v4u){cvtpk(p1[0], p1[1]), cvtpk(p1[2], p1[3]), cvtpk(p1[4], p1[5]), cvtpk(p1[6], p1[7])};
            pw[3] = (v4u){cvtpk(p1[8], p1[9]), cvtpk(p1[10], p1[11]), cvtpk(p1[12], p1[13]), cvtpk(p1[14], p1[15])};
            const LAS unsigned char* vb = L + AT_V + cur * 8192 + ((lane >> 4) & 1) * 32 + (lane & 3) * 8 + (4 * hi + ((lane & 15) >> 2)) * 64;
#pragma unroll
            for (int d0 = 0; d0 < 2; ++d0)
#pragma unroll
                for (int ks = 0; ks < 4; ++ks) { const s16x4 lo = vtr(vb + d0 * 4096 + ks * 1024), hh = vtr(vb + d0 * 4096 + ks * 1024 + 512);
                    const bf16x8 vf = (bf16x8){lo[0], lo[1], lo[2], lo[3], hh[0], hh[1], hh[2], hh[3]};
                    o[d0] = __builtin_amdgcn_mfma_f32_32x32x16_bf16(__builtin_bit_cast(bf16x8, pw[ks]), vf, o[d0], 0, 0, 0); }
        }
        if (jt + 1 < NTILE) { *(LAS v4u*)(L + AT_K + (cur ^ 1) * 8192 + stoff) = kreg; *(LAS v4u*)(L + AT_V + (cur ^ 1) * 8192 + stoff) = vreg; }
        __syncthreads();
    }
    lrun = swapsum(lrun);
    if (hi == 0) wsf[32 + r32] = lrun;
    LDS_WAIT(); asm volatile("" ::: "memory");
    LAS bf16* stg = (LAS bf16*)(L + AT_OST) + wid * 2048;
#pragma unroll
    for (int r = 0; r < 16; ++r) { const int orow = crow(r, hi); const float rl = 1.f / wsf[32 + orow];
        stg[orow * 64 + r32] = (bf16)f2bf(o[0][r] * rl); stg[orow * 64 + 32 + r32] = (bf16)f2bf(o[1][r] * rl); }
    LDS_WAIT(); asm volatile("" ::: "memory");
    bf16* Ow = mix + (mb + q0 + wid * 32) * DM + h * HD;
#pragma unroll
    for (int i = 0; i < 4; ++i) { const int row = i * 8 + (lane >> 3), ch = lane & 7; const v4u v = *(const LAS v4u*)(stg + row * 64 + ch * 8); *(GAS v4u*)(Ow + (size_t)row * DM + ch * 8) = v; }
}

__device__ __forceinline__ void attn_queue(Frame& F, unsigned* head) {
    volatile LAS unsigned* slot = (volatile LAS unsigned*)(F.lds + MISC_OFF + 64);
    for (;;) {
        __syncthreads();
        if (F.tid == 0) *slot = __hip_atomic_fetch_add(head, 1u, __ATOMIC_RELAXED, __HIP_MEMORY_SCOPE_AGENT);
        __syncthreads();
        const unsigned u = *slot;
        if (u >= 512u) break;
        const int bh = (int)(u & 31u), qb = 15 - (int)(u >> 5);
        attn_unit(F, bh >> 4, bh & 15, qb);
    }
}

#ifndef REP_PHASE
#define REP_PHASE -1
#endif
#ifndef REP_EXTRA
#define REP_EXTRA 1
#endif
#ifndef MK_PER_PHASE
#define MK_PER_PHASE 0
#endif
constexpr int NPHASE = 15;
__global__ void __launch_bounds__(NT, 2) hymba_fwd(Args args) {
    extern __shared__ __attribute__((aligned(16))) unsigned char lds[];
    Frame F;
    F.lds = (LAS unsigned char*)lds;
    F.tid = threadIdx.x; F.lane = F.tid & 63; F.wave = __builtin_amdgcn_readfirstlane(F.tid >> 6);
    F.G = gridDim.x; F.bid = blockIdx.x; F.in = args.in; F.hz = args.out; F.ws = args.ws;
    volatile LAS unsigned* MISC = (volatile LAS unsigned*)(F.lds + MISC_OFF);
    for (int u = F.tid; u < (LDS_BYTES - LDSCTL_OFF) / 4; u += NT) ((LAS unsigned*)(F.lds + LDSCTL_OFF))[u] = 0u;
    __syncthreads();
    gu32* ctl = (gu32*)(F.ws + WS_CTL);
    XcdBarrier bar; bar.bar = (unsigned*)(ctl + CW_BAR); bar.x = 0; bar.st = nullptr;
    if (!MK_PER_PHASE) bar = xcd_barrier_post((unsigned*)(ctl + CW_BAR), MISC + 8);
    const int lo = args.ph_lo, hi = args.ph_hi;
#define IN(k) (lo <= (k) && (k) < hi)
#define SEAM(k) do { if (IN(k) && IN((k) + 1)) xcd_barrier(bar); } while (0)
    bf16* const Wgu = (bf16*)(F.ws + WS_WGU); bf16* const Wd = (bf16*)(F.ws + WS_WD); bf16* const Win = (bf16*)(F.ws + WS_WIN); bf16* const Wout = (bf16*)(F.ws + WS_WOUT);
    bf16* const Wpg = (bf16*)(F.ws + WS_WPG); bf16* const Wpu = (bf16*)(F.ws + WS_WPU);
    bf16* const XB = (bf16*)(F.ws + WS_XB); bf16* const BIG = (bf16*)(F.ws + WS_BIG); bf16* const MIX = (bf16*)(F.ws + WS_MIX); bf16* const EB = (bf16*)(F.ws + WS_SCAN); bf16* const PB = (bf16*)(F.ws + WS_PB);

    if (IN(0)) {
        int base = 0;
        ffn_weights(F, 2, 3, 4, base);
        transpose_job(F, F.in[7], DM, DM, INC, Win, DM, 0, base);
        transpose_job(F, F.in[20], DM, DM, DM, Wout, DM, 0, base);
        transpose_job(F, F.in[29], DM, DM, DM, Wpg, DM, 0, base);
        transpose_job(F, F.in[28], PLE, PLE, DM, Wpu, PLE, 0, base);
        transpose_job(F, F.in[11], 64, 64, RW, (bf16*)(F.ws + WS_SMALL + SM_W2T), 64, 0, base);
        transpose_job(F, F.in[13], 64, 64, RW, (bf16*)(F.ws + WS_SMALL + SM_A2T), 64, 0, base);
        transpose_job(F, F.in[14], 160, 192, RW, (bf16*)(F.ws + WS_SMALL + SM_G2T), 192, 0, base);
        convert_bf16(F, F.in[0], XB, (size_t)M * DM);
        convert_bf16(F, F.in[1], PB, (size_t)M * PLE);
    }
    SEAM(0);
    if (IN(1)) { pg8::Gemm g{XB, Wgu, M, NGU, DM}; pg8::StaticOrder S; S.init(M, NGU, F.G, F.bid); pg8::EpiSwiGLU E{BIG, DFF};
        pg8::gemm_phase<pg8::EpiSwiGLU, pg8::StaticOrder, true, true>(F.lds, g, S, E); }
    SEAM(1);
    if (IN(2)) { pg8::Gemm g{BIG, Wd, M, DM, DFF}; pg8::StaticOrder S; S.init(M, DM, F.G, F.bid); pg8::EpiResid E{F.in[0], F.hz, DM, ALPHA, 0.5f};
        pg8::gemm_phase<pg8::EpiResid, pg8::StaticOrder, true, true>(F.lds, g, S, E); }
    SEAM(2);
    if (IN(3)) { ln_phase<true>(F, F.hz, F.in[5], F.in[6], XB); int base = 0; ffn_weights(F, 23, 24, 25, base); }
    SEAM(3);
    if (IN(4)) { pg8::Gemm g{XB, Win, M, INP, DM}; pg8::StaticOrder S; S.init(M, INP, F.G, F.bid); pg8::EpiBf16<0> E{BIG, INP, nullptr, 0, 0, 1.f};
        pg8::gemm_phase<pg8::EpiBf16<0>, pg8::StaticOrder, true, true>(F.lds, g, S, E); }
    SEAM(4);
    if (IN(5)) { kmean_tasks(F); for (int t = F.bid; t < M / 32; t += F.G) prep_tile(F, t); }
    SEAM(5);
    if (IN(6)) {
        for (int t = F.bid; t < 128; t += F.G) scan_task(F, t);
        attn_queue(F, (unsigned*)(ctl + CW_QUEUE));
    }
    SEAM(6);
    if (MK_PER_PHASE && lo == 15 && F.bid < 128) scan_task(F, F.bid);
    if (MK_PER_PHASE && lo == 16) attn_queue(F, (unsigned*)(ctl + CW_QUEUE) + 64);
    if (IN(7)) rw_finalize(F);
    SEAM(7);
    if (IN(8)) { { pg8::Gemm g{MIX, Wout, M, DM, DM}; pg8::StaticOrder S; S.init(M, DM, F.G, F.bid); pg8::EpiResid E{F.hz, F.hz, DM, ALPHA, 1.0f};
          pg8::gemm_phase<pg8::EpiResid, pg8::StaticOrder, true, true>(F.lds, g, S, E); }
        { pg8::Gemm g{PB, Wpu, M, DM, PLE}; pg8::StaticOrder S; S.init(M, DM, F.G, F.bid); pg8::EpiBf16<0> E{EB, DM, nullptr, 0, 0, 1.f};
          pg8::gemm_phase<pg8::EpiBf16<0>, pg8::StaticOrder, true, true>(F.lds, g, S, E); } }
    SEAM(8);
    if (IN(9)) ln_phase<true>(F, F.hz, F.in[21], F.in[22], XB);
    SEAM(9);
    if (IN(10)) { pg8::Gemm g{XB, Wgu, M, NGU, DM}; pg8::StaticOrder S; S.init(M, NGU, F.G, F.bid); pg8::EpiSwiGLU E{BIG, DFF};
        pg8::gemm_phase<pg8::EpiSwiGLU, pg8::StaticOrder, true, true>(F.lds, g, S, E); }
    SEAM(10);
    if (IN(11)) { pg8::Gemm g{BIG, Wd, M, DM, DFF}; pg8::StaticOrder S; S.init(M, DM, F.G, F.bid); pg8::EpiResid E{F.hz, F.hz, DM, ALPHA, 0.5f};
        pg8::gemm_phase<pg8::EpiResid, pg8::StaticOrder, true, true>(F.lds, g, S, E); }
    SEAM(11);
    if (IN(12)) ln_phase<true>(F, F.hz, F.in[26], F.in[27], XB);
    SEAM(12);
    if (IN(13)) { pg8::Gemm g{XB, Wpg, M, DM, DM}; pg8::StaticOrder S; S.init(M, DM, F.G, F.bid); pg8::EpiPle E{F.hz, F.hz, EB, F.in[30], DM, ALPHA};
        pg8::gemm_phase<pg8::EpiPle, pg8::StaticOrder, true, true>(F.lds, g, S, E); }
    SEAM(13);
    if (IN(14)) {
        if (!MK_PER_PHASE && xb_ld((unsigned*)(ctl + CW_BAR) + XB_TMO) != 0u) {
            const float q = __builtin_nanf(""); for (size_t i = (size_t)F.bid * NT + F.tid; i < (size_t)M * DM; i += (size_t)F.G * NT) F.hz[i] = q;
        } else ln_phase<false>(F, F.hz, F.in[31], F.in[32], nullptr);
    }
#undef IN
#undef SEAM
}

extern "C" void kernel_launch(void* const* d_in, const int* in_sizes, int n_in, void* d_out, int out_size, void* d_ws, size_t ws_size, hipStream_t stream) {
    static int grid = 0;
    if (grid == 0) {
        if (n_in != 33 || out_size != M * DM || ws_size < WS_END) { fprintf(stderr, "kernel_launch: unexpected problem (n_in %d out %d ws %zu, need %zu); nothing launched\n", n_in, out_size, ws_size, (size_t)WS_END); grid = -1; return; }
        int dev = 0, cus = 0;
        if (hipGetDevice(&dev) != hipSuccess || hipDeviceGetAttribute(&cus, hipDeviceAttributeMultiprocessorCount, dev) != hipSuccess) { grid = -1; return; }
        if (hipFuncSetAttribute((const void*)hymba_fwd, hipFuncAttributeMaxDynamicSharedMemorySize, LDS_BYTES) != hipSuccess) { fprintf(stderr, "kernel_launch: hipFuncSetAttribute failed\n"); grid = -1; return; }
        grid = cus > 0 ? cus : 256;
        fprintf(stderr, "kernel_launch: grid %d, ws %zu\n", grid, ws_size);
    }
    if (grid < 0) return;
    (void)hipMemsetAsync((char*)d_ws + WS_CTL, 0, CTL_ZERO_BYTES, stream);
    Args a{};
    for (int i = 0; i < 33; ++i) a.in[i] = (const float*)d_in[i];
    a.out = (float*)d_out; a.ws = (unsigned char*)d_ws;
#if MK_PER_PHASE
    for (int p = 0; p < NPHASE; ++p) { a.ph_lo = p; a.ph_hi = p + 1; const int reps = (p == REP_PHASE) ? 1 + REP_EXTRA : 1;
        for (int r = 0; r < reps; ++r) hipLaunchKernelGGL(hymba_fwd, dim3(grid), dim3(NT), LDS_BYTES, stream, a);
        if (p == 6 && REP_PHASE >= 15) { a.ph_lo = REP_PHASE; a.ph_hi = REP_PHASE + 1; hipLaunchKernelGGL(hymba_fwd, dim3(grid), dim3(NT), LDS_BYTES, stream, a); } }
#else
    a.ph_lo = 0; a.ph_hi = NPHASE;
    hipLaunchKernelGGL(hymba_fwd, dim3(grid), dim3(NT), LDS_BYTES, stream, a);
#endif
}
```

Measured before the change: 2.174 ms.

## Replace sequential RWKV-7 scan with chunked MFMA prepass and inter-chunk state scan

The per-timestep RWKV-7 recurrence (128 serial tasks over 4096 steps) is replaced by a chunked formulation. A new phase computes, for each 64-token chunk, the intra-chunk transition and output matrices using cumulative decay, triangular masks and a Neumann-style iterative inverse on MFMA. A second phase then scans 64 chunks per batch-head with matrix MFMAs, writing outputs directly. This exposes far more parallelism and tensor-core use in exchange for extra workspace traffic and bf16 rounding of chunk matrices. The weight transpose is also moved from the LN phase to after the scan and software-pipelined with double-buffered loads.

```diff
diff --git a/kernel.hip b/kernel.hip
--- a/kernel.hip
+++ b/kernel.hip
@@ -377,12 +377,14 @@
     return v;
 }
 
-__device__ __forceinline__ void transpose_item(const float* W, int Kvalid, int N, bf16* WT, int ldo, int orow0, LAS float* scr, int k0, int n0, int lane) {
-    f32x4 v[8];
-#pragma unroll
-    for (int i = 0; i < 8; ++i) { const int kk = (lane >> 3) + 8 * i; v[i] = (f32x4){0.f, 0.f, 0.f, 0.f}; if (k0 + kk < Kvalid) v[i] = *(const GAS f32x4*)(W + (size_t)(k0 + kk) * N + n0 + 4 * (lane & 7)); }
-#pragma unroll
-    for (int i = 0; i < 8; ++i) { const int kk = (lane >> 3) + 8 * i; LAS float* d = scr + kk * 33 + 4 * (lane & 7); d[0] = v[i][0]; d[1] = v[i][1]; d[2] = v[i][2]; d[3] = v[i][3]; }
+struct TrItem { f32x4 v[8]; };
+__device__ __forceinline__ void tr_load(TrItem& T, const float* W, int Kvalid, int N, int k0, int n0, int lane) {
+#pragma unroll
+    for (int i = 0; i < 8; ++i) { const int kk = (lane >> 3) + 8 * i; T.v[i] = (f32x4){0.f, 0.f, 0.f, 0.f}; if (k0 + kk < Kvalid) T.v[i] = *(const GAS f32x4*)(W + (size_t)(k0 + kk) * N + n0 + 4 * (lane & 7)); }
+}
+__device__ __forceinline__ void tr_store(const TrItem& T, bf16* WT, int ldo, int orow0, LAS float* scr, int k0, int lane) {
+#pragma unroll
+    for (int i = 0; i < 8; ++i) { const int kk = (lane >> 3) + 8 * i; LAS float* d = scr + kk * 33 + 4 * (lane & 7); d[0] = T.v[i][0]; d[1] = T.v[i][1]; d[2] = T.v[i][2]; d[3] = T.v[i][3]; }
     LDS_WAIT(); asm volatile("" ::: "memory");
     const int c = lane & 7;
 #pragma unroll
@@ -395,12 +397,19 @@
     LAS float* scr = (LAS float*)(F.lds + F.wave * 16384);
     const int gw = F.bid * NWAVES + F.wave, NGW = F.G * NWAVES;
     const int nblk = N / 32, items = (Kpad / 64) * nblk;
-    int first = (gw - base % NGW + NGW) % NGW;
-    for (int it = first; it < items; it += NGW) {
-        const int kb = it / nblk, nb = it % nblk, n0 = 32 * nb;
-        const int orow0 = (mode == 0) ? n0 : ((n0 >> 7) * 256 + (mode == 2 ? 128 : 0) + (n0 & 127));
-        transpose_item(W, Kvalid, N, WT, ldo, orow0, scr, 64 * kb, n0, F.lane);
-    }
+    const int first = (gw - base % NGW + NGW) % NGW;
+#define TR_DECODE(it, k0_, n0_, orow_) const int k0_ = 64 * ((it) / nblk), n0_ = 32 * ((it) % nblk), orow_ = (mode == 0) ? n0_ : ((n0_ >> 7) * 256 + (mode == 2 ? 128 : 0) + (n0_ & 127))
+    TrItem A, B;
+    int it = first;
+    if (it < items) { TR_DECODE(it, k0, n0, orow); (void)orow; tr_load(A, W, Kvalid, N, k0, n0, F.lane); }
+    while (it < items) {
+        { const int nx = it + NGW; if (nx < items) { TR_DECODE(nx, k1, n1, orow1); (void)orow1; tr_load(B, W, Kvalid, N, k1, n1, F.lane); }
+          TR_DECODE(it, k0, n0, orow); (void)n0; tr_store(A, WT, ldo, orow, scr, k0, F.lane); it = nx; }
+        if (it >= items) break;
+        { const int nx = it + NGW; if (nx < items) { TR_DECODE(nx, k1, n1, orow1); (void)orow1; tr_load(A, W, Kvalid, N, k1, n1, F.lane); }
+          TR_DECODE(it, k0, n0, orow); (void)n0; tr_store(B, WT, ldo, orow, scr, k0, F.lane); it = nx; }
+    }
+#undef TR_DECODE
     base += items;
 }
 __device__ __forceinline__ void convert_bf16(Frame& F, const float* src, bf16* dst, size_t n) {
@@ -544,76 +553,178 @@
     __syncthreads();
 }
 
-#define DPP_ADD(x, ctrl) ((x) + __builtin_bit_cast(float, __builtin_amdgcn_update_dpp(0, __builtin_bit_cast(int, (x)), (ctrl), 0xF, 0xF, true)))
-constexpr int SC_T = 32, SC_ARR = SC_T * 256, SC_V = 5 * SC_ARR, SC_BUF = SC_V + SC_T * 64;
-struct ScanIn { f32x4 r, w, k, q, b; float v; };
-__device__ __forceinline__ void scan_task(Frame& F, int task) {
-    const int bh = task >> 2, quarter = task & 3, b = bh >> 4, h = bh & 15;
+__device__ __forceinline__ s16x4 vtr(const LAS unsigned char* p) { typedef short v4i16_t __attribute__((ext_vector_type(4))); return __builtin_bit_cast(s16x4, __builtin_amdgcn_ds_read_tr16_b64_v4i16((LAS v4i16_t*)p)); }
+constexpr int CP = 144, CMB = 64 * CP;
+enum { C_AT = 0, C_BT, C_KT, C_RT, C_BP, C_KP, C_VV, C_Q0, C_Q1, C_X0, C_X1, C_AK, C_BR, C_KR, C_NSLOT };
+static_assert(C_NSLOT * CMB <= RING_BYTES, "chunk pre-pass LDS");
+constexpr int C_SMALL = 132096;
+constexpr size_t CH_UNIT = 32768, CH_TT = 0, CH_PT = 8192, CH_HT = 16384, CH_YV = 24576;
+__device__ __forceinline__ bf16x8 trfrag(const LAS unsigned char* Mt, int k0, int c0, int lane) {
+    const LAS unsigned char* p = Mt + (k0 + 8 * (lane >> 5) + ((lane & 15) >> 2)) * CP + (c0 + 16 * ((lane >> 4) & 1) + 4 * (lane & 3)) * 2;
+    const s16x4 lo = vtr(p), hh = vtr(p + 4 * CP);
+    return (bf16x8){lo[0], lo[1], lo[2], lo[3], hh[0], hh[1], hh[2], hh[3]};
+}
+template <bool A_TR, bool B_TR>
+__device__ __forceinline__ f32x16 tile_mm(const LAS unsigned char* A, int r0, const LAS unsigned char* B, int c0, f32x16 acc, int lane) {
+    const int r32 = lane & 31, hi = lane >> 5;
+#pragma unroll
+    for (int ks = 0; ks < 4; ++ks) {
+        const bf16x8 af = A_TR ? trfrag(A, 16 * ks, r0, lane) : *(const LAS bf16x8*)(A + (r0 + r32) * CP + (16 * ks + 8 * hi) * 2);
+        const bf16x8 bf = B_TR ? trfrag(B, 16 * ks, c0, lane) : *(const LAS bf16x8*)(B + (c0 + r32) * CP + (16 * ks + 8 * hi) * 2);
+        acc = __builtin_amdgcn_mfma_f32_32x32x16_bf16(af, bf, acc, 0, 0, 0);
+    }
+    return acc;
+}
+__device__ __forceinline__ void tile_store_lds(LAS unsigned char* Z, int r0, int c0, const f32x16& v, int lane) {
+    const int r32 = lane & 31, hi = lane >> 5;
+#pragma unroll
+    for (int r = 0; r < 16; ++r) *(LAS bf16*)(Z + (r0 + crow(r, hi)) * CP + (c0 + r32) * 2) = (bf16)f2bf(v[r]);
+}
+__device__ __forceinline__ void tile_store_glb_t(bf16* G, int r0, int c0, const f32x16& v, int lane) {
+    const int r32 = lane & 31, hi = lane >> 5;
+#pragma unroll
+    for (int g = 0; g < 4; ++g) { v2u w; w.x = pk2(v[4 * g], v[4 * g + 1]); w.y = pk2(v[4 * g + 2], v[4 * g + 3]);
+        *(GAS v2u*)(G + (size_t)(c0 + r32) * 64 + r0 + 8 * g + 4 * hi) = w; }
+}
+__device__ __forceinline__ void chunk_prepass(Frame& F, int unit) {
+    const int bh = unit >> 6, c = unit & 63, b = bh >> 4, h = bh & 15;
+    const size_t m0 = (size_t)b * SEQ + (size_t)c * 64;
     const bf16* SR = (const bf16*)(F.ws + WS_SCAN);
-    float* Y = (float*)(F.ws + WS_XB);
     LAS unsigned char* L = F.lds;
-    const size_t mb = (size_t)b * SEQ;
-    if (F.tid >= 256) {
-        const int lt = F.tid - 256, pi = lt & 31, ts = lt >> 5;
-        const int vt = lt >> 3, vp = lt & 7;
-        unsigned reg[5][4], vreg;
-        const GAS unsigned* gsrc[5];
-#pragma unroll
-        for (int a = 0; a < 5; ++a) { const int arr = (a < 3) ? a : a + 1;
-            gsrc[a] = (const GAS unsigned*)(SR + (size_t)arr * M * RW + mb * RW + h * HD) + pi; }
-        const GAS unsigned* vsrc = (const GAS unsigned*)(SR + (size_t)3 * M * RW + mb * RW + h * HD + 16 * quarter) + vp;
-#define SC_LOAD(c) do { _Pragma("unroll") for (int a = 0; a < 5; ++a) _Pragma("unroll") for (int q = 0; q < 4; ++q) reg[a][q] = gsrc[a][(size_t)((c) * SC_T + ts + 8 * q) * (RW / 2)]; \
-        vreg = vsrc[(size_t)((c) * SC_T + vt) * (RW / 2)]; } while (0)
-#define SC_WRITE(bufo) do { _Pragma("unroll") for (int a = 0; a < 5; ++a) _Pragma("unroll") for (int q = 0; q < 4; ++q) { float lo = bflo(reg[a][q]), hi_ = bfhi(reg[a][q]); \
-            if (a == 1) { lo = __expf(-lo); hi_ = __expf(-hi_); } \
-            typedef float f32x2w __attribute__((ext_vector_type(2))); *(LAS f32x2w*)(L + (bufo) + a * SC_ARR + (ts + 8 * q) * 256 + pi * 8) = (f32x2w){lo, hi_}; } \
-        { typedef float f32x2w __attribute__((ext_vector_type(2))); *(LAS f32x2w*)(L + (bufo) + SC_V + vt * 64 + vp * 8) = (f32x2w){bflo(vreg), bfhi(vreg)}; } } while (0)
-        SC_LOAD(0); SC_WRITE(0); SC_LOAD(1);
+    LAS float* totals = (LAS float*)(L + C_SMALL); LAS float* gend = totals + 512;
+    bf16* CH = (bf16*)(F.ws + WS_WGU + (size_t)unit * CH_UNIT);
+    const int lane = F.lane, w = F.wave, r32 = lane & 31, hi = lane >> 5;
+    {
+        const int j = F.tid & 63, tg = F.tid >> 6;
+        float r_[8], e_[8], kp_[8], v_[8], kk_[8], bb_[8];
+#pragma unroll
+        for (int i = 0; i < 8; ++i) { const size_t o = (m0 + 8 * tg + i) * RW + h * HD + j;
+            r_[i] = bf2f(SR[o]); e_[i] = bf2f(SR[(size_t)M * RW + o]); kp_[i] = bf2f(SR[(size_t)2 * M * RW + o]); v_[i] = bf2f(SR[(size_t)3 * M * RW + o]);
+            kk_[i] = bf2f(SR[(size_t)4 * M * RW + o]); bb_[i] = bf2f(SR[(size_t)5 * M * RW + o]); }
+        float cs[8]; cs[0] = e_[0];
+#pragma unroll
+        for (int i = 1; i < 8; ++i) cs[i] = cs[i - 1] + e_[i];
+        totals[tg * 64 + j] = cs[7];
         __syncthreads();
-        for (int c = 0; c < SEQ / SC_T; ++c) {
-            if (c + 1 < SEQ / SC_T) { SC_WRITE(((c + 1) & 1) * SC_BUF); if (c + 2 < SEQ / SC_T) SC_LOAD(c + 2); }
+        float pre = 0.f, tot = 0.f;
+#pragma unroll
+        for (int g = 0; g < 8; ++g) { const float t_ = totals[g * 64 + j]; tot += t_; if (g < tg) pre += t_; }
+        if (tg == 0) gend[j] = __expf(-tot);
+#pragma unroll
+        for (int i = 0; i < 8; ++i) { const int t = 8 * tg + i; const float ct = pre + cs[i];
+            const float Gt = __expf(-ct), Gp = __expf(-(ct - e_[i])), iG = __expf(ct), gE = __expf(ct - tot);
+            const int o = t * CP + j * 2;
+            *(LAS bf16*)(L + C_AT * CMB + o) = (bf16)f2bf(-kk_[i] * Gp);
+            *(LAS bf16*)(L + C_BT * CMB + o) = (bf16)f2bf(bb_[i] * iG);
+            *(LAS bf16*)(L + C_KT * CMB + o) = (bf16)f2bf(kp_[i] * iG);
+            *(LAS bf16*)(L + C_RT * CMB + o) = (bf16)f2bf(r_[i] * Gt);
+            *(LAS bf16*)(L + C_BP * CMB + o) = (bf16)f2bf(bb_[i] * gE);
+            *(LAS bf16*)(L + C_KP * CMB + o) = (bf16)f2bf(kp_[i] * gE);
+            *(LAS bf16*)(L + C_VV * CMB + o) = (bf16)f2bf(v_[i]);
+            *(LAS bf16*)(L + C_X0 * CMB + o) = (t == j) ? (bf16)0x3f80 : (bf16)0; }
+        __syncthreads();
+    }
+    {
+        const int p = w >> 1, tr = w & 1;
+        const LAS unsigned char* A = L + ((p & 1) ? C_KT : C_BT) * CMB; const LAS unsigned char* B = L + ((p >> 1) ? C_RT : C_AT) * CMB;
+        LAS unsigned char* Z = L + (p == 0 ? C_Q0 : p == 1 ? C_AK : p == 2 ? C_BR : C_KR) * CMB;
+#pragma unroll
+        for (int tc = 0; tc < 2; ++tc) { f32x16 acc = {};
+            if (tr <= tc) { acc = tile_mm<false, false>(A, 32 * tr, B, 32 * tc, acc, lane);
+#pragma unroll
+                for (int r = 0; r < 16; ++r) { const int s_ = 32 * tr + crow(r, hi), t_ = 32 * tc + r32; const bool keep = (p < 2) ? (s_ < t_) : (s_ <= t_); acc[r] = keep ? acc[r] : 0.f; } }
+            tile_store_lds(Z, 32 * tr, 32 * tc, acc, lane); }
+        __syncthreads();
+    }
+    {
+        const int tr = (w >> 1) & 1, tc = w & 1; f32x16 xacc = {};
+        if (w < 4 && tr == tc) {
+#pragma unroll
+            for (int r = 0; r < 16; ++r) xacc[r] = (crow(r, hi) == r32) ? 1.f : 0.f; }
+#pragma unroll 1
+        for (int k = 0; k < 6; ++k) {
+            const LAS unsigned char* Xc = L + ((k & 1) ? C_X1 : C_X0) * CMB; const LAS unsigned char* Qc = L + ((k & 1) ? C_Q1 : C_Q0) * CMB;
+            LAS unsigned char* Xn = L + ((k & 1) ? C_X0 : C_X1) * CMB; LAS unsigned char* Qn = L + ((k & 1) ? C_Q0 : C_Q1) * CMB;
+            if (w < 4) { if (tr <= tc) xacc = tile_mm<false, true>(Xc, 32 * tr, Qc, 32 * tc, xacc, lane);
+                tile_store_lds(Xn, 32 * tr, 32 * tc, xacc, lane); }
+            else if (k < 5) { f32x16 q = {}; if (tr <= tc) q = tile_mm<false, true>(Qc, 32 * tr, Qc, 32 * tc, q, lane);
+                tile_store_lds(Qn, 32 * tr, 32 * tc, q, lane); }
             __syncthreads();
         }
-#undef SC_LOAD
-#undef SC_WRITE
-    } else {
-        const int il = F.tid >> 4, jg = F.tid & 15;
-        float S0 = 0.f, S1 = 0.f, S2 = 0.f, S3 = 0.f, yq = 0.f, ykeep = 0.f;
-        float* yp = Y + mb * RW + h * HD + 16 * quarter + il;
-#define SC_LD(X, tt) do { X.r = *(const LAS f32x4*)(B + 0 * SC_ARR + (tt) * 256 + jg * 16); X.w = *(const LAS f32x4*)(B + 1 * SC_ARR + (tt) * 256 + jg * 16); \
-        X.k = *(const LAS f32x4*)(B + 2 * SC_ARR + (tt) * 256 + jg * 16); X.q = *(const LAS f32x4*)(B + 3 * SC_ARR + (tt) * 256 + jg * 16); \
-        X.b = *(const LAS f32x4*)(B + 4 * SC_ARR + (tt) * 256 + jg * 16); X.v = *(const LAS float*)(B + SC_V + (tt) * 64 + il * 4); } while (0)
-#define SC_STEP(X, tt) do { \
-        float sp = (S0 * X.q[0] + S1 * X.q[1]) + (S2 * X.q[2] + S3 * X.q[3]); \
-        const float vk0 = X.v * X.k[0], vk1 = X.v * X.k[1], vk2 = X.v * X.k[2], vk3 = X.v * X.k[3]; \
-        sp = DPP_ADD(sp, 0xB1); yq = DPP_ADD(yq, 0xB1); sp = DPP_ADD(sp, 0x4E); yq = DPP_ADD(yq, 0x4E); \
-        sp = DPP_ADD(sp, 0x141); yq = DPP_ADD(yq, 0x141); sp = DPP_ADD(sp, 0x140); yq = DPP_ADD(yq, 0x140); \
-        ykeep = (jg == (((tt) + 15) & 15)) ? yq : ykeep;                       \
-        if ((((tt) & 15) == 0) && (c > 0 || (tt) > 0)) yp[(size_t)(c * SC_T + (tt) - 16 + jg) * RW] = ykeep; \
-        S0 = S0 * X.w[0] + (vk0 - sp * X.b[0]); S1 = S1 * X.w[1] + (vk1 - sp * X.b[1]); S2 = S2 * X.w[2] + (vk2 - sp * X.b[2]); S3 = S3 * X.w[3] + (vk3 - sp * X.b[3]); \
-        yq = (S0 * X.r[0] + S1 * X.r[1]) + (S2 * X.r[2] + S3 * X.r[3]); } while (0)
+    }
+    {
+        const int tr = (w >> 1) & 1, tc = w & 1; f32x16 acc = {};
+        if (w < 4) { acc = tile_mm<true, true>(L + C_AT * CMB, 32 * tr, L + C_X0 * CMB, 32 * tc, acc, lane); tile_store_lds(L + C_BT * CMB, 32 * tr, 32 * tc, acc, lane); }
+        else { if (tr <= tc) acc = tile_mm<false, true>(L + C_AK * CMB, 32 * tr, L + C_X0 * CMB, 32 * tc, acc, lane); tile_store_lds(L + C_KT * CMB, 32 * tr, 32 * tc, acc, lane); }
         __syncthreads();
-        for (int c = 0; c < SEQ / SC_T; ++c) {
-            const LAS unsigned char* B = L + (c & 1) * SC_BUF;
-            ScanIn A, Bn;
-            SC_LD(A, 0);
-#pragma unroll
-            for (int tt = 0; tt < SC_T; tt += 2) {
-                SC_LD(Bn, tt + 1); __builtin_amdgcn_sched_barrier(0);
-                SC_STEP(A, tt); __builtin_amdgcn_sched_barrier(0);
-                if (tt + 2 < SC_T) SC_LD(A, tt + 2);
-                __builtin_amdgcn_sched_barrier(0);
-                SC_STEP(Bn, tt + 1); __builtin_amdgcn_sched_barrier(0);
-            }
-            __syncthreads();
-        }
-        yq = DPP_ADD(yq, 0xB1); yq = DPP_ADD(yq, 0x4E); yq = DPP_ADD(yq, 0x141); yq = DPP_ADD(yq, 0x140);
-        ykeep = (jg == 15) ? yq : ykeep;
-        yp[(size_t)(SEQ - 16 + jg) * RW] = ykeep;
-#undef SC_LD
-#undef SC_STEP
-    }
+    }
+    {
+        const int p = w >> 1, tr = w & 1;
+        const LAS unsigned char* A = L + ((p & 1) ? C_KT : C_BT) * CMB; const LAS unsigned char* B = L + ((p >> 1) ? C_BR : C_BP) * CMB;
+#pragma unroll
+        for (int tc = 0; tc < 2; ++tc) { f32x16 acc = {};
+            acc = tile_mm<false, true>(A, 32 * tr, B, 32 * tc, acc, lane);
+            if (p == 0) {
+#pragma unroll
+                for (int r = 0; r < 16; ++r) if (32 * tr + crow(r, hi) == 32 * tc + r32) acc[r] += gend[32 * tc + r32];
+                tile_store_glb_t(CH + CH_TT / 2, 32 * tr, 32 * tc, acc, lane);
+            } else if (p == 1) {
+#pragma unroll
+                for (int r = 0; r < 16; ++r) acc[r] += bf2f(*(const LAS bf16*)(L + C_KP * CMB + (32 * tr + crow(r, hi)) * CP + (32 * tc + r32) * 2));
+                tile_store_lds(L + C_Q0 * CMB, 32 * tr, 32 * tc, acc, lane);
+            } else if (p == 2) {
+#pragma unroll
+                for (int g = 0; g < 4; ++g) { const v2u rw_ = *(const LAS v2u*)(L + C_RT * CMB + (32 * tc + r32) * CP + (32 * tr + 8 * g + 4 * hi) * 2);
+                    acc[4 * g] += bflo(rw_.x); acc[4 * g + 1] += bfhi(rw_.x); acc[4 * g + 2] += bflo(rw_.y); acc[4 * g + 3] += bfhi(rw_.y); }
+                tile_store_glb_t(CH + CH_PT / 2, 32 * tr, 32 * tc, acc, lane);
+            } else {
+#pragma unroll
+                for (int r = 0; r < 16; ++r) acc[r] += bf2f(*(const LAS bf16*)(L + C_KR * CMB + (32 * tr + crow(r, hi)) * CP + (32 * tc + r32) * 2));
+                tile_store_lds(L + C_Q1 * CMB, 32 * tr, 32 * tc, acc, lane);
+            } }
+        __syncthreads();
+    }
+    {
+        const int tr = (w >> 1) & 1, tc = w & 1; f32x16 acc = {};
+        acc = tile_mm<true, true>(L + C_VV * CMB, 32 * tr, L + ((w < 4) ? C_Q0 : C_Q1) * CMB, 32 * tc, acc, lane);
+        tile_store_glb_t(CH + ((w < 4) ? CH_HT : CH_YV) / 2, 32 * tr, 32 * tc, acc, lane);
+        __syncthreads();
+    }
+}
+__device__ __forceinline__ void chunk_scan(Frame& F, int bh) {
+    const int b = bh >> 4, h = bh & 15;
+    LAS unsigned char* L = F.lds;
+    float* Y = (float*)(F.ws + WS_XB);
+    const int lane = F.lane, w = F.wave, r32 = lane & 31, hi = lane >> 5;
+    const int tr = (w >> 1) & 1, tc = w & 1; const bool isS = w < 4;
+    for (int i = F.tid; i < 2 * CMB / 4; i += NT) ((LAS unsigned*)L)[i] = 0u;
+    const bf16* CHb = (const bf16*)(F.ws + WS_WGU + (size_t)(bh * 64) * CH_UNIT);
+    const bf16* Bsrc = CHb + (isS ? CH_TT : CH_PT) / 2 + (size_t)(32 * tc + r32) * 64 + 8 * hi;
+    const bf16* Csrc = CHb + (isS ? CH_HT : CH_YV) / 2 + (size_t)(32 * tc + r32) * 64 + 32 * tr + 4 * hi;
+    bf16x8 bf0[4], bf1[4], bf2[4], bf3[4]; v2u ci0[4], ci1[4], ci2[4], ci3[4];
+#define CS_LOAD(BF, CI, cc) do { _Pragma("unroll") for (int ks = 0; ks < 4; ++ks) BF[ks] = *(const GAS bf16x8*)(Bsrc + (size_t)(cc) * (CH_UNIT / 2) + 16 * ks); \
+        _Pragma("unroll") for (int g = 0; g < 4; ++g) CI[g] = *(const GAS v2u*)(Csrc + (size_t)(cc) * (CH_UNIT / 2) + 8 * g); } while (0)
+#define CS_STEP(BF, CI, c) do { \
+        const LAS unsigned char* Sc = L + ((c) & 1) * CMB; LAS unsigned char* Sn = L + (((c) & 1) ^ 1) * CMB; \
+        f32x16 acc; \
+        _Pragma("unroll") for (int g = 0; g < 4; ++g) { acc[4 * g] = bflo(CI[g].x); acc[4 * g + 1] = bfhi(CI[g].x); acc[4 * g + 2] = bflo(CI[g].y); acc[4 * g + 3] = bfhi(CI[g].y); } \
+        _Pragma("unroll") for (int ks = 0; ks < 4; ++ks) acc = __builtin_amdgcn_mfma_f32_32x32x16_bf16(trfrag(Sc, 16 * ks, 32 * tr, lane), BF[ks], acc, 0, 0, 0); \
+        if ((c) + 4 < 64) CS_LOAD(BF, CI, (c) + 4); \
+        if (isS) { \
+            _Pragma("unroll") for (int g = 0; g < 4; ++g) { v2u o; o.x = pk2(acc[4 * g], acc[4 * g + 1]); o.y = pk2(acc[4 * g + 2], acc[4 * g + 3]); \
+                *(LAS v2u*)(Sn + (32 * tc + r32) * CP + (32 * tr + 8 * g + 4 * hi) * 2) = o; } \
+        } else { \
+            float* yp = Y + ((size_t)b * SEQ + (size_t)(c) * 64 + 32 * tc + r32) * RW + h * HD + 32 * tr + 4 * hi; \
+            _Pragma("unroll") for (int g = 0; g < 4; ++g) *(GAS f32x4*)(yp + 8 * g) = (f32x4){acc[4 * g], acc[4 * g + 1], acc[4 * g + 2], acc[4 * g + 3]}; \
+        } \
+        asm volatile("s_waitcnt lgkmcnt(0)" ::: "memory"); __builtin_amdgcn_s_barrier(); asm volatile("" ::: "memory"); } while (0)
+    CS_LOAD(bf0, ci0, 0); CS_LOAD(bf1, ci1, 1); CS_LOAD(bf2, ci2, 2); CS_LOAD(bf3, ci3, 3);
     __syncthreads();
+#pragma unroll 1
+    for (int c = 0; c < 64; c += 4) { CS_STEP(bf0, ci0, c); CS_STEP(bf1, ci1, c + 1); CS_STEP(bf2, ci2, c + 2); CS_STEP(bf3, ci3, c + 3); }
+    __syncthreads();
+#undef CS_STEP
+#undef CS_LOAD
 }
 __device__ __forceinline__ void rw_finalize(Frame& F) {
     const int gw = F.bid * NWAVES + F.wave, NGW = F.G * NWAVES;
@@ -634,7 +745,6 @@
     if (d < 16) return d;
     return 16 + (d >= 19) + (d >= 21) + (d >= 24) + (d >= 27) + (d >= 31) + (d >= 35) + (d >= 40) + (d >= 46) + (d >= 52) + (d >= 59) + (d >= 67) + (d >= 77) + (d >= 87) + (d >= 99) + (d >= 113);
 }
-__device__ __forceinline__ s16x4 vtr(const LAS unsigned char* p) { typedef short v4i16_t __attribute__((ext_vector_type(4))); return __builtin_bit_cast(s16x4, __builtin_amdgcn_ds_read_tr16_b64_v4i16((LAS v4i16_t*)p)); }
 __device__ __forceinline__ unsigned cvtpk(float lo, float hi) { typedef float f2 __attribute__((ext_vector_type(2))); typedef __bf16 b2 __attribute__((ext_vector_type(2))); f2 v = {lo, hi}; b2 b = __builtin_convertvector(v, b2); return __builtin_bit_cast(unsigned, b); }
 __device__ __forceinline__ float swapmax(float m) { auto rr = __builtin_amdgcn_permlane32_swap(__float_as_uint(m), __float_as_uint(m), false, false); return fmaxf(__uint_as_float(rr[0]), __uint_as_float(rr[1])); }
 __device__ __forceinline__ float swapsum(float m) { auto rr = __builtin_amdgcn_permlane32_swap(__float_as_uint(m), __float_as_uint(m), false, false); return __uint_as_float(rr[0]) + __uint_as_float(rr[1]); }
@@ -778,7 +888,7 @@
 #ifndef MK_PER_PHASE
 #define MK_PER_PHASE 0
 #endif
-constexpr int NPHASE = 15;
+constexpr int NPHASE = 16;
 __global__ void __launch_bounds__(NT, 2) hymba_fwd(Args args) {
     extern __shared__ __attribute__((aligned(16))) unsigned char lds[];
     Frame F;
@@ -818,41 +928,43 @@
     if (IN(2)) { pg8::Gemm g{BIG, Wd, M, DM, DFF}; pg8::StaticOrder S; S.init(M, DM, F.G, F.bid); pg8::EpiResid E{F.in[0], F.hz, DM, ALPHA, 0.5f};
         pg8::gemm_phase<pg8::EpiResid, pg8::StaticOrder, true, true>(F.lds, g, S, E); }
     SEAM(2);
-    if (IN(3)) { ln_phase<true>(F, F.hz, F.in[5], F.in[6], XB); int base = 0; ffn_weights(F, 23, 24, 25, base); }
+    if (IN(3)) ln_phase<true>(F, F.hz, F.in[5], F.in[6], XB);
     SEAM(3);
     if (IN(4)) { pg8::Gemm g{XB, Win, M, INP, DM}; pg8::StaticOrder S; S.init(M, INP, F.G, F.bid); pg8::EpiBf16<0> E{BIG, INP, nullptr, 0, 0, 1.f};
         pg8::gemm_phase<pg8::EpiBf16<0>, pg8::StaticOrder, true, true>(F.lds, g, S, E); }
     SEAM(4);
     if (IN(5)) { kmean_tasks(F); for (int t = F.bid; t < M / 32; t += F.G) prep_tile(F, t); }
     SEAM(5);
-    if (IN(6)) {
-        for (int t = F.bid; t < 128; t += F.G) scan_task(F, t);
+    if (IN(6)) for (int u = F.bid; u < BATCH * NH * 64; u += F.G) chunk_prepass(F, u);
+    SEAM(6);
+    if (IN(7)) {
+        for (int t = F.bid; t < BATCH * NH; t += F.G) chunk_scan(F, t);
         attn_queue(F, (unsigned*)(ctl + CW_QUEUE));
     }
-    SEAM(6);
-    if (MK_PER_PHASE && lo == 15 && F.bid < 128) scan_task(F, F.bid);
-    if (MK_PER_PHASE && lo == 16) attn_queue(F, (unsigned*)(ctl + CW_QUEUE) + 64);
-    if (IN(7)) rw_finalize(F);
     SEAM(7);
-    if (IN(8)) { { pg8::Gemm g{MIX, Wout, M, DM, DM}; pg8::StaticOrder S; S.init(M, DM, F.G, F.bid); pg8::EpiResid E{F.hz, F.hz, DM, ALPHA, 1.0f};
+    if (MK_PER_PHASE && lo == 20) for (int t = F.bid; t < BATCH * NH; t += F.G) chunk_scan(F, t);
+    if (MK_PER_PHASE && lo == 21) attn_queue(F, (unsigned*)(ctl + CW_QUEUE) + 64);
+    if (IN(8)) { rw_finalize(F); int base = 0; ffn_weights(F, 23, 24, 25, base); }
+    SEAM(8);
+    if (IN(9)) { { pg8::Gemm g{MIX, Wout, M, DM, DM}; pg8::StaticOrder S; S.init(M, DM, F.G, F.bid); pg8::EpiResid E{F.hz, F.hz, DM, ALPHA, 1.0f};
           pg8::gemm_phase<pg8::EpiResid, pg8::StaticOrder, true, true>(F.lds, g, S, E); }
         { pg8::Gemm g{PB, Wpu, M, DM, PLE}; pg8::StaticOrder S; S.init(M, DM, F.G, F.bid); pg8::EpiBf16<0> E{EB, DM, nullptr, 0, 0, 1.f};
           pg8::gemm_phase<pg8::EpiBf16<0>, pg8::StaticOrder, true, true>(F.lds, g, S, E); } }
-    SEAM(8);
-    if (IN(9)) ln_phase<true>(F, F.hz, F.in[21], F.in[22], XB);
     SEAM(9);
-    if (IN(10)) { pg8::Gemm g{XB, Wgu, M, NGU, DM}; pg8::StaticOrder S; S.init(M, NGU, F.G, F.bid); pg8::EpiSwiGLU E{BIG, DFF};
+    if (IN(10)) ln_phase<true>(F, F.hz, F.in[21], F.in[22], XB);
+    SEAM(10);
+    if (IN(11)) { pg8::Gemm g{XB, Wgu, M, NGU, DM}; pg8::StaticOrder S; S.init(M, NGU, F.G, F.bid); pg8::EpiSwiGLU E{BIG, DFF};
         pg8::gemm_phase<pg8::EpiSwiGLU, pg8::StaticOrder, true, true>(F.lds, g, S, E); }
-    SEAM(10);
-    if (IN(11)) { pg8::Gemm g{BIG, Wd, M, DM, DFF}; pg8::StaticOrder S; S.init(M, DM, F.G, F.bid); pg8::EpiResid E{F.hz, F.hz, DM, ALPHA, 0.5f};
+    SEAM(11);
+    if (IN(12)) { pg8::Gemm g{BIG, Wd, M, DM, DFF}; pg8::StaticOrder S; S.init(M, DM, F.G, F.bid); pg8::EpiResid E{F.hz, F.hz, DM, ALPHA, 0.5f};
         pg8::gemm_phase<pg8::EpiResid, pg8::StaticOrder, true, true>(F.lds, g, S, E); }
-    SEAM(11);
-    if (IN(12)) ln_phase<true>(F, F.hz, F.in[26], F.in[27], XB);
     SEAM(12);
-    if (IN(13)) { pg8::Gemm g{XB, Wpg, M, DM, DM}; pg8::StaticOrder S; S.init(M, DM, F.G, F.bid); pg8::EpiPle E{F.hz, F.hz, EB, F.in[30], DM, ALPHA};
+    if (IN(13)) ln_phase<true>(F, F.hz, F.in[26], F.in[27], XB);
+    SEAM(13);
+    if (IN(14)) { pg8::Gemm g{XB, Wpg, M, DM, DM}; pg8::StaticOrder S; S.init(M, DM, F.G, F.bid); pg8::EpiPle E{F.hz, F.hz, EB, F.in[30], DM, ALPHA};
         pg8::gemm_phase<pg8::EpiPle, pg8::StaticOrder, true, true>(F.lds, g, S, E); }
-    SEAM(13);
-    if (IN(14)) {
+    SEAM(14);
+    if (IN(15)) {
         if (!MK_PER_PHASE && xb_ld((unsigned*)(ctl + CW_BAR) + XB_TMO) != 0u) {
             const float q = __builtin_nanf(""); for (size_t i = (size_t)F.bid * NT + F.tid; i < (size_t)M * DM; i += (size_t)F.G * NT) F.hz[i] = q;
         } else ln_phase<false>(F, F.hz, F.in[31], F.in[32], nullptr);
@@ -879,7 +991,7 @@
 #if MK_PER_PHASE
     for (int p = 0; p < NPHASE; ++p) { a.ph_lo = p; a.ph_hi = p + 1; const int reps = (p == REP_PHASE) ? 1 + REP_EXTRA : 1;
         for (int r = 0; r < reps; ++r) hipLaunchKernelGGL(hymba_fwd, dim3(grid), dim3(NT), LDS_BYTES, stream, a);
-        if (p == 6 && REP_PHASE >= 15) { a.ph_lo = REP_PHASE; a.ph_hi = REP_PHASE + 1; hipLaunchKernelGGL(hymba_fwd, dim3(grid), dim3(NT), LDS_BYTES, stream, a); } }
+        if (p == 7 && REP_PHASE >= 20) { a.ph_lo = REP_PHASE; a.ph_hi = REP_PHASE + 1; hipLaunchKernelGGL(hymba_fwd, dim3(grid), dim3(NT), LDS_BYTES, stream, a); } }
 #else
     a.ph_lo = 0; a.ph_hi = NPHASE;
     hipLaunchKernelGGL(hymba_fwd, dim3(grid), dim3(NT), LDS_BYTES, stream, a);
```

After: 1.994 ms. 8.3% less time.
